# Kernel tuning notes

Hardware: AMD Instinct MI355X
Metric: run time of the kernel (lower is better)

## Reference

```python
"""One inference step (DEPTH = 2 layers) of a hybrid autoregressive decoder.

Each layer: one combined input projection whose columns are split between an
RWKV-7 head group (16 heads x 64) and a native-sparse-attention head group
(16 query heads x 64, 4 KV heads; compressed / selected / sliding-window
branches, each with its own K/V columns, merged by sigmoid gates). The two
group outputs are concatenated into one output projection, followed by DeepNorm
post-LayerNorm, then a PEER product-key expert channel mixer with DeepNorm
post-LayerNorm. No positional encoding (NoPE).

Inputs
  x_prompt     (BATCH, SEQ, D_MODEL)          prompt tokens, positions 0..SEQ-1
  x_sample     (DEC_BATCH, DEC_SEQ, D_MODEL)  new tokens at PAST_LEN..PAST_LEN+DEC_SEQ-1
  cache_cmp_kv (DEPTH, N_POOL, PAGE_SIZE, 2, NSA_KV_HEADS, HEAD_DIM) paged raw K/V rows, compressed branch
  cache_sel_kv (DEPTH, N_POOL, PAGE_SIZE, 2, NSA_KV_HEADS, HEAD_DIM) paged raw K/V rows, selected branch
  page_table   (DEC_BATCH, N_PAGES) int32, N_PAGES = PAST_LEN // PAGE_SIZE
  state_win_kv (DEPTH, DEC_BATCH, WIN_BUF, 2, NSA_KV_HEADS, HEAD_DIM) window K/V, WIN_BUF = min(WINDOW, PAST_LEN)
  state_rwkv   (DEPTH, DEC_BATCH, H_RWKV, HEAD_DIM, HEAD_DIM) RWKV-7 matrix state (value x key)
  state_shift  (DEPTH, DEC_BATCH, 1, RWKV_COLS) previous projected RWKV row (token-shift buffer)
  followed by the weights (leading DEPTH axis).
Output tuple
  y_prompt (BATCH, SEQ, D_MODEL), y_sample (DEC_BATCH, DEC_SEQ, D_MODEL),
  new_cmp_kv_prompt (DEPTH, BATCH, SEQ, 2, KVH, HD), new_sel_kv_prompt (same),
  new_win_kv_prompt (DEPTH, BATCH, WIN_BUF, 2, KVH, HD), new_rwkv_prompt (DEPTH, BATCH, H_RWKV, HD, HD),
  new_shift_prompt (DEPTH, BATCH, 1, RWKV_COLS),
  new_cmp_kv_sample (DEPTH, DEC_BATCH, DEC_SEQ, 2, KVH, HD), new_sel_kv_sample (same),
  new_win_kv_sample (DEPTH, DEC_BATCH, WIN_BUF, 2, KVH, HD), new_rwkv_sample (DEPTH, DEC_BATCH, H_RWKV, HD, HD),
  new_shift_sample (DEPTH, DEC_BATCH, 1, RWKV_COLS)
"""
import math
import jax, jax.numpy as jnp
from jax import lax

D_MODEL = 2048
BATCH = 4
SEQ = 2048
DEPTH = 2
DEC_BATCH = 8
DEC_SEQ = 4
PAST_LEN = 16384
PAGE_SIZE = 128

HEAD_DIM = 64
D_MIX = D_MODEL
D_RWKV = D_MIX // 2
D_NSA = D_MIX - D_RWKV
H_RWKV = D_RWKV // HEAD_DIM
H_NSA = D_NSA // HEAD_DIM
NSA_KV_HEADS = 4
NSA_GROUP = H_NSA // NSA_KV_HEADS
NSA_KV_COLS = NSA_KV_HEADS * HEAD_DIM
CMP_BLOCK = 32
SEL_BLOCK = 64
SEL_TOPN = 16
WINDOW = 512
Q_BLOCK = 128
W_LORA = 64
A_LORA = 64
G_LORA = 160
RWKV_COLS = 3 * D_RWKV + W_LORA + A_LORA + G_LORA
NSA_COLS = D_NSA + 6 * NSA_KV_COLS + 3 * H_NSA
IN_COLS = RWKV_COLS + NSA_COLS
P_HEADS = 8
N_KEYS = 128
N_EXPERTS = N_KEYS * N_KEYS
P_DKEY = 256
P_TOPK = 16
P_TOK_BLOCK = 128
LN_EPS = 1e-5
GN_EPS = 64e-5
DEEPNORM_ALPHA = (2 * DEPTH) ** 0.25
DEEPNORM_BETA = (8 * DEPTH) ** -0.25
FORCE_SCORE = 1e4
NEG_INF = -1e30


def layer_norm(x, g, b):
    xf = x.astype(jnp.float32)
    mu = xf.mean(-1, keepdims=True)
    var = jnp.mean(jnp.square(xf - mu), -1, keepdims=True)
    return ((xf - mu) * lax.rsqrt(var + LN_EPS) * g + b).astype(x.dtype)


def masked_softmax(s, mask):
    s = jnp.where(mask, s.astype(jnp.float32), NEG_INF)
    p = jax.nn.softmax(s, axis=-1)
    return jnp.where(mask, p, 0.0)


def rwkv_time_mix(xr, shift_prev, s0, p):
    B, T, _ = xr.shape
    dt = xr.dtype
    prev = jnp.concatenate([shift_prev.astype(dt), xr[:, :-1]], axis=1)
    xs = xr + p['rwkv_mu'] * (prev - xr)
    cuts = [D_RWKV, 2 * D_RWKV, 3 * D_RWKV, 3 * D_RWKV + W_LORA, 3 * D_RWKV + W_LORA + A_LORA]
    r, k, v, wl, al, gl = jnp.split(xs, cuts, axis=-1)
    w = -jax.nn.softplus(-(p['rwkv_w0'] + jnp.tanh(wl) @ p['rwkv_w2'])) - 0.5
    decay = jnp.exp(-jnp.exp(w))
    a = jax.nn.sigmoid(p['rwkv_a0'] + al @ p['rwkv_a2'])
    g = jax.nn.sigmoid(gl) @ p['rwkv_g2']
    hd = lambda t: t.reshape(B, T, H_RWKV, HEAD_DIM)
    kkf = hd(k * p['rwkv_k_k']).astype(jnp.float32)
    kk = (kkf * lax.rsqrt(jnp.maximum(jnp.sum(kkf * kkf, -1, keepdims=True), 1e-24))).astype(dt)
    k = k * (1.0 + (a - 1.0) * p['rwkv_k_a'])
    r, decay, k, v, a = hd(r), hd(decay), hd(k), hd(v), hd(a)

    def step(S, inp):
        r_t, d_t, k_t, v_t, kk_t, a_t = inp
        sk = jnp.einsum('bhvk,bhk->bhv', S, kk_t)
        S = (S * d_t[:, :, None, :] - sk[..., None] * (kk_t * a_t)[:, :, None, :]
             + v_t[..., None] * k_t[:, :, None, :])
        return S, jnp.einsum('bhvk,bhk->bhv', S, r_t)

    seq_first = lambda t: jnp.moveaxis(t, 1, 0)
    s_T, y = lax.scan(step, s0.astype(dt), (seq_first(r), seq_first(decay), seq_first(k),
                                            seq_first(v), seq_first(kk), seq_first(a)))
    y = jnp.moveaxis(y, 0, 1).astype(jnp.float32)
    mu = y.mean(-1, keepdims=True)
    var = jnp.mean(jnp.square(y - mu), -1, keepdims=True)
    yn = ((y - mu) * lax.rsqrt(var + GN_EPS)).reshape(B, T, D_RWKV) * p['rwkv_gn_g'] + p['rwkv_gn_b']
    bonus = jnp.sum(r * k * p['rwkv_r_k'], -1, keepdims=True) * v
    out = (yn.astype(dt) + bonus.reshape(B, T, D_RWKV)) * g
    return out, s_T, xr[:, -1:]


def nsa_mix(xn, past_cmp, past_sel, win_prefix, pos0, n_keep, cmp_w):
    B, T, _ = xn.shape
    dt = xn.dtype
    cuts = [D_NSA + i * NSA_KV_COLS for i in range(7)]
    q, kc, vc, ksl, vsl, kw, vw, gl = jnp.split(xn, cuts, axis=-1)
    kvh = lambda t: t.reshape(B, T, NSA_KV_HEADS, HEAD_DIM)
    new_cmp = jnp.stack([kvh(kc), kvh(vc)], axis=2)
    new_sel = jnp.stack([kvh(ksl), kvh(vsl)], axis=2)
    new_win = jnp.stack([kvh(kw), kvh(vw)], axis=2)
    L = past_cmp.shape[1] + T
    L_pad = -(-L // SEL_BLOCK) * SEL_BLOCK
    pad = lambda t: jnp.pad(t, ((0, 0), (0, L_pad - L), (0, 0), (0, 0), (0, 0)))
    full_cmp = pad(jnp.concatenate([past_cmp.astype(dt), new_cmp], axis=1))
    full_sel = pad(jnp.concatenate([past_sel.astype(dt), new_sel], axis=1))
    n_cmp = L_pad // CMP_BLOCK
    n_sel = L_pad // SEL_BLOCK
    cblk = full_cmp.reshape(B, n_cmp, CMP_BLOCK, 2, NSA_KV_HEADS, HEAD_DIM)
    kcb = jnp.einsum('bnlkd,l->bnkd', cblk[:, :, :, 0], cmp_w[0])
    vcb = jnp.einsum('bnlkd,l->bnkd', cblk[:, :, :, 1], cmp_w[1])
    sblk = full_sel.reshape(B, n_sel, SEL_BLOCK, 2, NSA_KV_HEADS, HEAD_DIM)
    ksb = jnp.transpose(sblk[:, :, :, 0], (0, 3, 1, 2, 4))
    vsb = jnp.transpose(sblk[:, :, :, 1], (0, 3, 1, 2, 4))
    n_prefix = win_prefix.shape[1]
    win_pad = jnp.concatenate([jnp.zeros((B, WINDOW, 2, NSA_KV_HEADS, HEAD_DIM), dt),
                               win_prefix.astype(dt), new_win], axis=1)
    q = q.reshape(B, T, NSA_KV_HEADS, NSA_GROUP, HEAD_DIM)
    gates = jax.nn.sigmoid(gl.reshape(B, T, NSA_KV_HEADS, NSA_GROUP, 3))
    qc = math.gcd(T, Q_BLOCK)
    n_chunks = T // qc
    top_n = min(SEL_TOPN, n_sel)
    scale = HEAD_DIM ** -0.5
    bi = jnp.arange(B)[:, None, None, None]
    hi = jnp.arange(NSA_KV_HEADS)[None, None, :, None]
    cmp_end = (jnp.arange(n_cmp) + 1) * CMP_BLOCK - 1
    blk = jnp.arange(n_sel)
    lw = WINDOW - 1 + qc
    jw = jnp.arange(lw)
    iw = jnp.arange(qc)

    def chunk(args):
        c, q_c, g_c = args
        qpos = pos0 + c * qc + jnp.arange(qc)
        q_c = q_c * scale
        s = jnp.einsum('bqkgd,bnkd->bqkgn', q_c, kcb)
        p_c = masked_softmax(s, (cmp_end[None, :] <= qpos[:, None])[None, :, None, None, :])
        o_cmp = jnp.einsum('bqkgn,bnkd->bqkgd', p_c.astype(dt), vcb)
        imp = p_c.sum(3).reshape(B, qc, NSA_KV_HEADS, n_sel, SEL_BLOCK // CMP_BLOCK).sum(-1)
        cur = (qpos // SEL_BLOCK)[None, :, None, None]
        forced = (blk == 0) | (blk == cur) | (blk == cur - 1)
        imp = jnp.where(blk > cur, -1.0, jnp.where(forced, FORCE_SCORE, imp))
        top_val, top_idx = lax.top_k(imp, top_n)
        k_g = ksb[bi, hi, top_idx]
        v_g = vsb[bi, hi, top_idx]
        s = jnp.einsum('bqkgd,bqknld->bqkgnl', q_c, k_g)
        kpos = top_idx[..., None] * SEL_BLOCK + jnp.arange(SEL_BLOCK)
        m = (top_val >= 0)[..., None] & (kpos <= qpos[None, :, None, None, None])
        p_s = masked_softmax(s.reshape(B, qc, NSA_KV_HEADS, NSA_GROUP, top_n * SEL_BLOCK),
                             m.reshape(B, qc, NSA_KV_HEADS, 1, top_n * SEL_BLOCK))
        o_sel = jnp.einsum('bqkgnl,bqknld->bqkgd',
                           p_s.reshape(B, qc, NSA_KV_HEADS, NSA_GROUP, top_n, SEL_BLOCK).astype(dt), v_g)
        start = n_prefix + c * qc + 1
        wkv = lax.dynamic_slice_in_dim(win_pad, start, lw, axis=1)
        s = jnp.einsum('bqkgd,bjkd->bqkgj', q_c, wkv[:, :, 0])
        m = ((jw[None, :] >= iw[:, None]) & (jw[None, :] <= iw[:, None] + WINDOW - 1)
             & (start + jw[None, :] >= WINDOW))
        p_w = masked_softmax(s, m[None, :, None, None, :])
        o_win = jnp.einsum('bqkgj,bjkd->bqkgd', p_w.astype(dt), wkv[:, :, 1])
        return g_c[..., 0:1] * o_cmp + g_c[..., 1:2] * o_sel + g_c[..., 2:3] * o_win

    chunks = lambda t: jnp.moveaxis(t.reshape(B, n_chunks, qc, *t.shape[2:]), 1, 0)
    out = lax.map(chunk, (jnp.arange(n_chunks), chunks(q), chunks(gates)))
    out = jnp.moveaxis(out, 0, 1).reshape(B, T, D_NSA)
    return out, new_cmp, new_sel, win_pad[:, -n_keep:]


def peer_ffn(x, wq, subkeys, u_tab, v_tab):
    B, T, D = x.shape
    n = B * T
    xt = x.reshape(n, D)
    q = (xt @ wq).reshape(n, P_HEADS, 2, P_DKEY // 2)
    s = jnp.einsum('nhcd,hckd->nhck', q, subkeys).astype(jnp.float32)
    hv, hix = lax.top_k(s, P_TOPK)
    cand = (hv[:, :, 0, :, None] + hv[:, :, 1, None, :]).reshape(n, P_HEADS, P_TOPK * P_TOPK)
    cand_e = (hix[:, :, 0, :, None] * N_KEYS + hix[:, :, 1, None, :]).reshape(n, P_HEADS, P_TOPK * P_TOPK)
    tv, tpos = lax.top_k(cand, P_TOPK)
    expert = jnp.take_along_axis(cand_e, tpos, axis=-1)
    gate = jax.nn.softmax(tv, axis=-1).astype(x.dtype)
    cb = math.gcd(n, P_TOK_BLOCK)

    def block(args):
        xb, eb, gb = args
        h = jax.nn.gelu(jnp.einsum('cd,chkd->chk', xb, u_tab[eb]), approximate=False)
        return jnp.einsum('chk,chkd->cd', gb * h, v_tab[eb])

    out = lax.map(block, (xt.reshape(n // cb, cb, D), expert.reshape(n // cb, cb, P_HEADS, P_TOPK),
                          gate.reshape(n // cb, cb, P_HEADS, P_TOPK)))
    return out.reshape(B, T, D)


def hybrid_layer(x, pos0, past_cmp, past_sel, win_prefix, shift_prev, rwkv_s0, n_keep, p):
    proj = x @ p['w_in']
    y_r, s_T, new_shift = rwkv_time_mix(proj[..., :RWKV_COLS], shift_prev, rwkv_s0, p)
    y_n, new_cmp, new_sel, new_win = nsa_mix(proj[..., RWKV_COLS:], past_cmp, past_sel, win_prefix,
                                             pos0, n_keep, p['nsa_cmp_w'])
    h = jnp.concatenate([y_r, y_n], axis=-1) @ p['w_out']
    x = layer_norm(DEEPNORM_ALPHA * x + h, p['ln1_g'], p['ln1_b'])
    f = peer_ffn(x, p['peer_wq'], p['peer_subkeys'], p['peer_u'], p['peer_v'])
    x = layer_norm(DEEPNORM_ALPHA * x + f, p['ln2_g'], p['ln2_b'])
    return x, (new_cmp, new_sel, new_win, s_T, new_shift)


def setup_inputs(seed: int = 0) -> dict:
    key = jax.random.key(seed)
    ks = jax.random.split(key, 40)
    n_pages = PAST_LEN // PAGE_SIZE
    n_used = DEC_BATCH * n_pages
    n_pool = n_used + n_used // 4
    win_buf = min(WINDOW, PAST_LEN)
    f32 = jnp.float32
    nrm = lambda k, shape, s: s * jax.random.normal(k, shape, f32)
    page_table = jax.random.permutation(ks[0], n_pool)[:n_used].reshape(DEC_BATCH, n_pages).astype(jnp.int32)
    kv_tail = (2, NSA_KV_HEADS, HEAD_DIM)
    return {
        'x_prompt': nrm(ks[1], (BATCH, SEQ, D_MODEL), 1.0),
        'x_sample': nrm(ks[2], (DEC_BATCH, DEC_SEQ, D_MODEL), 1.0),
        'cache_cmp_kv': nrm(ks[3], (DEPTH, n_pool, PAGE_SIZE) + kv_tail, 1.0),
        'cache_sel_kv': nrm(ks[4], (DEPTH, n_pool, PAGE_SIZE) + kv_tail, 1.0),
        'page_table': page_table,
        'state_win_kv': nrm(ks[5], (DEPTH, DEC_BATCH, win_buf) + kv_tail, 1.0),
        'state_rwkv': nrm(ks[6], (DEPTH, DEC_BATCH, H_RWKV, HEAD_DIM, HEAD_DIM), 0.3),
        'state_shift': nrm(ks[7], (DEPTH, DEC_BATCH, 1, RWKV_COLS), 1.0),
        'w_in': nrm(ks[8], (DEPTH, D_MODEL, IN_COLS), D_MODEL ** -0.5),
        'rwkv_mu': jax.random.uniform(ks[9], (DEPTH, RWKV_COLS), f32),
        'rwkv_w0': nrm(ks[10], (DEPTH, D_RWKV), 0.5) - 1.0,
        'rwkv_w2': nrm(ks[11], (DEPTH, W_LORA, D_RWKV), 0.5 * W_LORA ** -0.5),
        'rwkv_a0': nrm(ks[12], (DEPTH, D_RWKV), 0.5),
        'rwkv_a2': nrm(ks[13], (DEPTH, A_LORA, D_RWKV), 0.5 * A_LORA ** -0.5),
        'rwkv_g2': nrm(ks[14], (DEPTH, G_LORA, D_RWKV), G_LORA ** -0.5),
        'rwkv_k_k': 0.85 + nrm(ks[15], (DEPTH, D_RWKV), 0.05),
        'rwkv_k_a': 1.0 + nrm(ks[16], (DEPTH, D_RWKV), 0.05),
        'rwkv_r_k': nrm(ks[17], (DEPTH, H_RWKV, HEAD_DIM), 0.1),
        'rwkv_gn_g': 1.0 + nrm(ks[18], (DEPTH, D_RWKV), 0.01),
        'rwkv_gn_b': nrm(ks[19], (DEPTH, D_RWKV), 0.01),
        'nsa_cmp_w': (1.0 + nrm(ks[20], (DEPTH, 2, CMP_BLOCK), 0.1)) / CMP_BLOCK,
        'w_out': nrm(ks[21], (DEPTH, D_MIX, D_MODEL), DEEPNORM_BETA * D_MIX ** -0.5),
        'ln1_g': 1.0 + nrm(ks[22], (DEPTH, D_MODEL), 0.01),
        'ln1_b': nrm(ks[23], (DEPTH, D_MODEL), 0.01),
        'peer_wq': nrm(ks[24], (DEPTH, D_MODEL, P_HEADS * P_DKEY), D_MODEL ** -0.5),
        'peer_subkeys': nrm(ks[25], (DEPTH, P_HEADS, 2, N_KEYS, P_DKEY // 2), (P_DKEY // 2) ** -0.5),
        'peer_u': nrm(ks[26], (DEPTH, N_EXPERTS, D_MODEL), D_MODEL ** -0.5),
        'peer_v': nrm(ks[27], (DEPTH, N_EXPERTS, D_MODEL), DEEPNORM_BETA * P_HEADS ** -0.5),
        'ln2_g': 1.0 + nrm(ks[28], (DEPTH, D_MODEL), 0.01),
        'ln2_b': nrm(ks[29], (DEPTH, D_MODEL), 0.01),
    }


def reference(x_prompt, x_sample, cache_cmp_kv, cache_sel_kv, page_table, state_win_kv, state_rwkv,
              state_shift, w_in, rwkv_mu, rwkv_w0, rwkv_w2, rwkv_a0, rwkv_a2, rwkv_g2, rwkv_k_k,
              rwkv_k_a, rwkv_r_k, rwkv_gn_g, rwkv_gn_b, nsa_cmp_w, w_out, ln1_g, ln1_b, peer_wq,
              peer_subkeys, peer_u, peer_v, ln2_g, ln2_b):
    bp = x_prompt.shape[0]
    bs = x_sample.shape[0]
    dt = x_prompt.dtype
    n_pages = PAST_LEN // PAGE_SIZE
    past_len = n_pages * PAGE_SIZE
    n_keep = state_win_kv.shape[2]
    empty_kv = jnp.zeros((bp, 0, 2, NSA_KV_HEADS, HEAD_DIM), dt)
    zero_shift = jnp.zeros((bp, 1, RWKV_COLS), dt)
    zero_state = jnp.zeros((bp, H_RWKV, HEAD_DIM, HEAD_DIM), dt)
    yp, ys = x_prompt, x_sample
    st_p, st_s = [], []
    for l in range(DEPTH):
        p = {'w_in': w_in[l], 'rwkv_mu': rwkv_mu[l], 'rwkv_w0': rwkv_w0[l], 'rwkv_w2': rwkv_w2[l],
             'rwkv_a0': rwkv_a0[l], 'rwkv_a2': rwkv_a2[l], 'rwkv_g2': rwkv_g2[l],
             'rwkv_k_k': rwkv_k_k[l], 'rwkv_k_a': rwkv_k_a[l], 'rwkv_r_k': rwkv_r_k[l],
             'rwkv_gn_g': rwkv_gn_g[l], 'rwkv_gn_b': rwkv_gn_b[l], 'nsa_cmp_w': nsa_cmp_w[l],
             'w_out': w_out[l], 'ln1_g': ln1_g[l], 'ln1_b': ln1_b[l], 'peer_wq': peer_wq[l],
             'peer_subkeys': peer_subkeys[l], 'peer_u': peer_u[l], 'peer_v': peer_v[l],
             'ln2_g': ln2_g[l], 'ln2_b': ln2_b[l]}
        yp, sp = hybrid_layer(yp, 0, empty_kv, empty_kv, empty_kv, zero_shift, zero_state, n_keep, p)
        past_cmp = cache_cmp_kv[l, page_table].reshape(bs, past_len, 2, NSA_KV_HEADS, HEAD_DIM)
        past_sel = cache_sel_kv[l, page_table].reshape(bs, past_len, 2, NSA_KV_HEADS, HEAD_DIM)
        ys, ss = hybrid_layer(ys, past_len, past_cmp, past_sel, state_win_kv[l], state_shift[l],
                              state_rwkv[l], n_keep, p)
        st_p.append(sp)
        st_s.append(ss)
    stk = lambda sts, i: jnp.stack([s[i] for s in sts], axis=0)
    return (yp, ys, stk(st_p, 0), stk(st_p, 1), stk(st_p, 2), stk(st_p, 3), stk(st_p, 4),
            stk(st_s, 0), stk(st_s, 1), stk(st_s, 2), stk(st_s, 3), stk(st_s, 4))
```

## Files before the change

### kernel.hip

```cpp
#include <hip/hip_runtime.h>
#include <cstdio>
#include <cstdint>
namespace pg8 {
#define PG8_LAS __attribute__((address_space(3)))
typedef unsigned short bf16_t;
typedef short bf16x8 __attribute__((ext_vector_type(8)));
typedef float f32x4 __attribute__((ext_vector_type(4)));
typedef unsigned u32x4 __attribute__((ext_vector_type(4)));
constexpr int BM = 256, BK = 64, HALF = 128, HTB = HALF * BK * 2  , STAGE_BYTES = 8 * HTB, NXCD = 8, WGM = 8;

__host__ __device__ __forceinline__ int lds_byte(int r, int c) { const int st = (r >> 4) * 2 + (c >> 5), rr = r & 15, cc = c & 31, ob = rr * 64 + cc * 2; return st * 1024 + (ob ^ (((ob >> 9) & 1) << 5)); }
__host__ __device__ __forceinline__ void stage_rc(int b, int& R, int& C) { const int st = b / 1024, sb = b % 1024, swz = sb ^ (((sb >> 9) & 1) << 5); R = (st >> 1) * 16 + swz / 64; C = (st & 1) * 32 + (swz % 64) / 2; }
__host__ __device__ __forceinline__ int perm32(int rho) { const int n = rho >> 4, i = rho & 15; return 8 * (i >> 2) + 4 * n + (i & 3); }

struct Unit { int pm, pn; };
struct Gemm { const bf16_t* A; const bf16_t* Bt; int M, N, K; };

struct StaticOrder {
    int nM, nN, nwg, G, c;
    __host__ __device__ void init(int M, int N, int G_, int c_) { nM = M / BM; nN = N / BM; nwg = nM * nN; G = G_; c = c_; }
    __host__ __device__ bool next(int i, Unit& u) const {
        const long L = (long)i * G + c; if (L >= nwg) return false;
        int wgid = (int)L; { const int q = nwg / NXCD, r = nwg % NXCD, xcd = wgid % NXCD, off = wgid / NXCD; wgid = (xcd < r ? xcd * (q + 1) : r * (q + 1) + (xcd - r) * q) + off; }
        const int nig = WGM * nN, gid = wgid / nig, fm = gid * WGM, gsz = (nM - fm) < WGM ? (nM - fm) : WGM;
        u.pm = fm + ((wgid % nig) % gsz); u.pn = (wgid % nig) / gsz; return true;
    }
    __device__ __forceinline__ void a_ready(const Unit&) const {}
    __device__ __forceinline__ void done(const Unit&) const {}
};

__device__ __forceinline__ unsigned cvt_pk_bf16(float lo, float hi) { unsigned r; asm volatile("v_cvt_pk_bf16_f32 %0, %1, %2" : "=v"(r) : "v"(lo), "v"(hi)); return r; }
typedef float f32x2 __attribute__((ext_vector_type(2)));
struct EpiF32 {
    static constexpr bool PERM = false, AFTER_DRAIN = false;
    float* C; int ldc; const float* bias;
    __device__ __forceinline__ void operator()(const f32x4 (&acc)[2][2][4][2], const Unit& u, int wr, int wc, int fr, int fq) const {
        const int row0 = u.pm * BM + wr * 64 + fr, col0 = u.pn * BM + wc * 32 + 4 * fq;
        f32x4 bv[2][2];
#pragma unroll
        for (int bj = 0; bj < 2; ++bj)
#pragma unroll
            for (int n = 0; n < 2; ++n) bv[bj][n] = bias ? *(const f32x4*)(bias + col0 + bj * HALF + n * 16) : (f32x4){0.f, 0.f, 0.f, 0.f};
#pragma unroll
        for (int ai = 0; ai < 2; ++ai)
#pragma unroll
            for (int m = 0; m < 4; ++m) { float* rowp = C + (size_t)(row0 + ai * HALF + m * 16) * ldc + col0;
#pragma unroll
                for (int bj = 0; bj < 2; ++bj)
#pragma unroll
                    for (int n = 0; n < 2; ++n) *(f32x4*)(rowp + bj * HALF + n * 16) = acc[ai][bj][m][n] + bv[bj][n]; }
    }
};
template <class Epi, class Sched, bool ALIGN_EPI = false, bool SP2 = false>
__device__ __forceinline__ void gemm_phase(PG8_LAS unsigned char* lds, const Gemm g, const Sched& S, const Epi& E) {
    const int tid = threadIdx.x, wid = __builtin_amdgcn_readfirstlane(tid >> 6), lane = tid & 63, wr = wid >> 2, wc = wid & 3, fr = lane & 15, fq = lane >> 4;
    const int K = g.K, nt = K / BK;
    unsigned voffA[2], voffB[2];
#pragma unroll
    for (int i = 0; i < 2; ++i) { int R, C; stage_rc(tid * 16 + i * 8192, R, C); const int Rb = Epi::PERM ? ((R & ~31) + perm32(R & 31)) : R;
        voffA[i] = (unsigned)(R * K + C) * 2u; voffB[i] = (unsigned)(Rb * K + C) * 2u; }
    const size_t kstep = (size_t)(BK * 2);
    const size_t hstep = (size_t)HALF * K * 2;
    const size_t tstep = 2 * hstep;
    const unsigned ldsw = (unsigned)wid * 1024u;
    const int aoff = lds_byte(wr * 64 + fr, fq * 8), boff = lds_byte(wc * 32 + fr, fq * 8);
#define PG8_SA(b, h) (((b) * 2 + (h)) * HTB)
#define PG8_SB(b, h) ((4 + (b) * 2 + (h)) * HTB)
#define PG8_STAGE(bufoff, gbase, voff) do { _Pragma("unroll") for (int _i = 0; _i < 2; ++_i) \
        __builtin_amdgcn_global_load_lds((const unsigned*)((const char*)(gbase) + (voff)[_i]), (PG8_LAS unsigned*)(lds + (bufoff) + ldsw + _i * 8192), 16, 0, 0); } while (0)
#define PG8_LDA(dst, b, h) do { _Pragma("unroll") for (int m = 0; m < 4; ++m) _Pragma("unroll") for (int k = 0; k < 2; ++k) dst[m][k] = *(const PG8_LAS bf16x8*)(lds + PG8_SA(b, h) + aoff + m * 2048 + k * 1024); } while (0)
#define PG8_LDB(dst, b, h) do { _Pragma("unroll") for (int n = 0; n < 2; ++n) _Pragma("unroll") for (int k = 0; k < 2; ++k) dst[n][k] = *(const PG8_LAS bf16x8*)(lds + PG8_SB(b, h) + boff + n * 2048 + k * 1024); } while (0)
#define PG8_MMA(ai, bj, At, Bt) do { __builtin_amdgcn_s_setprio(1); _Pragma("unroll") for (int m = 0; m < 4; ++m) _Pragma("unroll") for (int n = 0; n < 2; ++n) _Pragma("unroll") for (int k = 0; k < 2; ++k) \
        acc[ai][bj][m][n] = __builtin_amdgcn_mfma_f32_16x16x32_bf16(Bt[n][k], At[m][k], acc[ai][bj][m][n], 0, 0, 0); __builtin_amdgcn_s_setprio(0); } while (0)
#define PG8_WAIT_V(n) asm volatile("s_waitcnt vmcnt(" #n ")" ::: "memory")
#define PG8_WAIT_L(n) asm volatile("s_waitcnt lgkmcnt(" #n ")" ::: "memory")
#define PG8_BAR __builtin_amdgcn_s_barrier()
#define PG8_SCHED __builtin_amdgcn_sched_barrier(0)
    Unit cur, nxt; int ui = 0;
    if (!S.next(0, cur)) return;
    f32x4 acc[2][2][4][2];
#pragma unroll
    for (int a = 0; a < 2; ++a)
#pragma unroll
        for (int b = 0; b < 2; ++b)
#pragma unroll
            for (int m = 0; m < 4; ++m)
#pragma unroll
                for (int n = 0; n < 2; ++n) acc[a][b][m][n] = (f32x4){0.f, 0.f, 0.f, 0.f};
    bf16x8 At[4][2], B0[2][2], B1[2][2];
    const char* cA = (const char*)g.A + (size_t)cur.pm * tstep; const char* cB = (const char*)g.Bt + (size_t)cur.pn * tstep;
    S.a_ready(cur);
    if constexpr (SP2) {
        PG8_STAGE(PG8_SB(0, 0), cB, voffB); PG8_STAGE(PG8_SB(0, 1), cB + hstep, voffB); PG8_STAGE(PG8_SA(0, 0), cA, voffA); PG8_STAGE(PG8_SA(0, 1), cA + hstep, voffA);
        if (wr == 1) PG8_BAR;
        PG8_WAIT_V(2); PG8_BAR;
        PG8_STAGE(PG8_SB(1, 0), cB + kstep, voffB); PG8_STAGE(PG8_SA(1, 0), cA + kstep, voffA); PG8_STAGE(PG8_SB(1, 1), cB + hstep + kstep, voffB);
        PG8_WAIT_V(6); PG8_BAR;
    } else {
        PG8_STAGE(PG8_SB(0, 0), cB, voffB); PG8_STAGE(PG8_SA(0, 0), cA, voffA); PG8_STAGE(PG8_SB(0, 1), cB + hstep, voffB); PG8_STAGE(PG8_SA(0, 1), cA + hstep, voffA);
        if (wr == 1) PG8_BAR;
        PG8_WAIT_V(4); PG8_BAR;
        PG8_STAGE(PG8_SB(1, 0), cB + kstep, voffB); PG8_STAGE(PG8_SA(1, 0), cA + kstep, voffA); PG8_STAGE(PG8_SB(1, 1), cB + hstep + kstep, voffB);
        PG8_WAIT_V(6); PG8_BAR;
    }
    for (;;) {
        const bool has_next = S.next(ui + 1, nxt);
        const char* nA = has_next ? (const char*)g.A + (size_t)nxt.pm * tstep : cA; const char* nB = has_next ? (const char*)g.Bt + (size_t)nxt.pn * tstep : cB;
        for (int t = 0; t < nt; t += 2) {
            const bool last = (t == nt - 2);
            const char* a1 = cA + (size_t)(t + 1) * kstep;
            const char* a2 = last ? nA : cA + (size_t)(t + 2) * kstep; const char* b2 = last ? nB : cB + (size_t)(t + 2) * kstep;
            const char* a3 = a2 + kstep; const char* b3 = b2 + kstep;
            if (last && has_next) S.a_ready(nxt);
            if constexpr (SP2) {
            PG8_LDB(B0, 0, 0); PG8_LDB(B1, 0, 1); PG8_SCHED; PG8_LDA(At, 0, 0); PG8_STAGE(PG8_SA(1, 1), a1 + hstep, voffA);
            PG8_WAIT_V(8); PG8_WAIT_L(0); PG8_BAR; PG8_MMA(0, 0, At, B0); PG8_MMA(0, 1, At, B1); PG8_BAR; PG8_SCHED;
            PG8_LDA(At, 0, 1); PG8_STAGE(PG8_SB(0, 0), b2, voffB); PG8_STAGE(PG8_SB(0, 1), b2 + hstep, voffB); PG8_STAGE(PG8_SA(0, 0), a2, voffA);
            PG8_WAIT_V(8); PG8_WAIT_L(0); PG8_BAR; PG8_MMA(1, 0, At, B0); PG8_MMA(1, 1, At, B1); PG8_BAR; PG8_SCHED;
            PG8_LDB(B0, 1, 0); PG8_LDB(B1, 1, 1); PG8_SCHED; PG8_LDA(At, 1, 0); PG8_STAGE(PG8_SA(0, 1), a2 + hstep, voffA);
            PG8_WAIT_V(8); PG8_WAIT_L(0); PG8_BAR; PG8_MMA(0, 0, At, B0); PG8_MMA(0, 1, At, B1); PG8_BAR; PG8_SCHED;
            PG8_LDA(At, 1, 1); PG8_STAGE(PG8_SB(1, 0), b3, voffB); PG8_STAGE(PG8_SB(1, 1), b3 + hstep, voffB); PG8_STAGE(PG8_SA(1, 0), a3, voffA);
            PG8_WAIT_V(8); PG8_WAIT_L(0); PG8_BAR; PG8_MMA(1, 0, At, B0); PG8_MMA(1, 1, At, B1); PG8_BAR; PG8_SCHED;
            } else {
            PG8_LDB(B0, 0, 0); PG8_SCHED; PG8_LDA(At, 0, 0); PG8_STAGE(PG8_SA(1, 1), a1 + hstep, voffA);
            PG8_WAIT_L(8); PG8_BAR; PG8_WAIT_L(0); PG8_MMA(0, 0, At, B0); PG8_BAR; PG8_SCHED;
            PG8_LDB(B1, 0, 1); PG8_STAGE(PG8_SB(0, 0), b2, voffB);
            PG8_BAR; PG8_WAIT_L(0); PG8_MMA(0, 1, At, B1); PG8_BAR;
            PG8_LDA(At, 0, 1); PG8_STAGE(PG8_SA(0, 0), a2, voffA);
            PG8_BAR; PG8_WAIT_L(0); PG8_MMA(1, 0, At, B0); PG8_BAR; PG8_SCHED;
            PG8_STAGE(PG8_SB(0, 1), b2 + hstep, voffB);
            PG8_WAIT_V(6); PG8_BAR; PG8_MMA(1, 1, At, B1); PG8_BAR;
            PG8_LDB(B0, 1, 0); PG8_SCHED; PG8_LDA(At, 1, 0); PG8_STAGE(PG8_SA(0, 1), a2 + hstep, voffA);
            PG8_WAIT_L(8); PG8_BAR; PG8_WAIT_L(0); PG8_MMA(0, 0, At, B0); PG8_BAR; PG8_SCHED;
            PG8_LDB(B1, 1, 1); PG8_STAGE(PG8_SB(1, 0), b3, voffB);
            PG8_BAR; PG8_WAIT_L(0); PG8_MMA(0, 1, At, B1); PG8_BAR;
            PG8_LDA(At, 1, 1); PG8_STAGE(PG8_SA(1, 0), a3, voffA);
            PG8_BAR; PG8_WAIT_L(0); PG8_MMA(1, 0, At, B0); PG8_BAR; PG8_SCHED;
            PG8_STAGE(PG8_SB(1, 1), b3 + hstep, voffB);
            PG8_WAIT_V(6); PG8_BAR; PG8_MMA(1, 1, At, B1); PG8_BAR;
            }
        }
        if constexpr (ALIGN_EPI) { if (wr == 0) PG8_BAR; }
        if constexpr (!Epi::AFTER_DRAIN) { E(acc, cur, wr, wc, fr, fq); S.done(cur); }
        if (!has_next) break;
#pragma unroll
        for (int a = 0; a < 2; ++a)
#pragma unroll
            for (int b = 0; b < 2; ++b)
#pragma unroll
                for (int m = 0; m < 4; ++m)
#pragma unroll
                    for (int n = 0; n < 2; ++n) acc[a][b][m][n] = (f32x4){0.f, 0.f, 0.f, 0.f};
        cur = nxt; cA = nA; cB = nB; ++ui;
        if constexpr (ALIGN_EPI) { if (wr == 1) PG8_BAR; }
    }
    PG8_WAIT_V(0);
    if constexpr (!ALIGN_EPI) { if (wr == 0) PG8_BAR; }
    PG8_BAR;
    if constexpr (Epi::AFTER_DRAIN) { E.fused(acc, cur, wr, wc, fr, fq, lds, wid, lane); S.done(cur); }
#undef PG8_SA
#undef PG8_SB
#undef PG8_STAGE
#undef PG8_LDA
#undef PG8_LDB
#undef PG8_MMA
#undef PG8_WAIT_V
#undef PG8_WAIT_L
#undef PG8_BAR
#undef PG8_SCHED
}
}
#define LAS __attribute__((address_space(3)))
#define XB_TMO      128
#define XB_XCNT(j)  (256  + 64 * (j))
#define XB_XSUB(j)  (1280 + 64 * (j))
#define XB_XGEN(j)  (2304 + 64 * (j))
#define XB_TOP      3328
#define XB_TOPGEN   3392
#define XCD_BAR_WORDS 3456
#define XB_SPIN_CAP (1u << 18)

__device__ __forceinline__ unsigned xb_ld(unsigned* p)              { return __hip_atomic_load(p, __ATOMIC_RELAXED, __HIP_MEMORY_SCOPE_AGENT); }
__device__ __forceinline__ unsigned xb_add(unsigned* p, unsigned v) { return __hip_atomic_fetch_add(p, v, __ATOMIC_RELAXED, __HIP_MEMORY_SCOPE_AGENT); }
__device__ __forceinline__ unsigned xb_xcc_id() { return (unsigned)__builtin_amdgcn_s_getreg((3 << 11) | 20) & 0xFu; }
#define XB_SPIN(cond, bar) do { unsigned _sp = 0; while (cond) { __builtin_amdgcn_s_sleep(1); \
    if ((++_sp & 255u) == 0u) { if (xb_ld(&(bar)[XB_TMO])) break; if (_sp > XB_SPIN_CAP) { atomicAdd(&(bar)[XB_TMO], 1u); break; } } } } while (0)

struct XcdBarrier {
    unsigned* bar; unsigned x;
    volatile LAS unsigned* st;
};

__device__ __forceinline__ XcdBarrier xcd_barrier_post(unsigned* bar, volatile LAS unsigned* st) {
    XcdBarrier b; b.bar = bar; b.x = xb_xcc_id(); b.st = st;
    if (threadIdx.x == 0) (void)xb_add(&bar[XB_XCNT(b.x)], 1u);
    return b;
}
__device__ __forceinline__ void xcd_barrier_complete(unsigned* bar, unsigned x, unsigned& nloc, unsigned& nx) {
    const unsigned G = gridDim.x * gridDim.y * gridDim.z;
    unsigned sum, cnt, mine, sp = 0u;
    for (;;) {
        sum = 0u; cnt = 0u; mine = 0u;
#pragma unroll
        for (unsigned j = 0; j < 16; ++j) { const unsigned c = xb_ld(&bar[XB_XCNT(j)]); sum += c; cnt += (c > 0u) ? 1u : 0u; mine = (j == x) ? c : mine; }
        if (sum == G) break;
        __builtin_amdgcn_s_sleep(1);
        if ((++sp & 255u) == 0u) { if (xb_ld(&bar[XB_TMO])) break; if (sp > XB_SPIN_CAP) { atomicAdd(&bar[XB_TMO], 1u); break; } }
    }
    nloc = mine > 0u ? mine : 1u; nx = cnt > 0u ? cnt : 1u;
}

__device__ __forceinline__ void xcd_barrier(const XcdBarrier& b) {
    asm volatile("s_waitcnt vmcnt(0)" ::: "memory");
    __syncthreads();
    if (threadIdx.x == 0) {
        unsigned* bar = b.bar;
        __builtin_amdgcn_s_waitcnt(0);
        unsigned nloc = b.st[0], nx = b.st[1];
        if (nloc == 0u) { xcd_barrier_complete(bar, b.x, nloc, nx); b.st[0] = nloc; b.st[1] = nx; }
        const unsigned old = xb_add(&bar[XB_XSUB(b.x)], 1u);
        const unsigned gen = old / nloc;
        if (old + 1u == (gen + 1u) * nloc) {
            __builtin_amdgcn_fence(__ATOMIC_RELEASE, "agent");
            asm volatile("s_waitcnt vmcnt(0)" ::: "memory");
            const unsigned og = xb_add(&bar[XB_TOP], 1u);
            const unsigned tg = og / nx;
            if (og + 1u == (tg + 1u) * nx) xb_add(&bar[XB_TOPGEN], 1u);
            else XB_SPIN(xb_ld(&bar[XB_TOPGEN]) == tg, bar);
            __builtin_amdgcn_fence(__ATOMIC_ACQUIRE, "agent");
            xb_add(&bar[XB_XGEN(b.x)], 1u);
            asm volatile("s_waitcnt vmcnt(0)" ::: "memory");
        } else {
            XB_SPIN(xb_ld(&bar[XB_XGEN(b.x)]) == gen, bar);
            __builtin_amdgcn_fence(__ATOMIC_ACQUIRE, "agent");
            asm volatile("s_waitcnt vmcnt(0)" ::: "memory");
        }
    }
    __syncthreads();
}

constexpr int NWAVES = 8, NTHREADS = 512;
constexpr int DM = 2048, NTP = 8192, NTS = 32, NT = 8224, MP = 8448;
constexpr int RW_COLS = 3360, Q_OFF = 3360, KC_OFF = 4384, KS_OFF = 4896, VS_OFF = 5152, KW_OFF = 5408, VW_OFF = 5664, GL_OFF = 5920, IN_COLS = 5968, PLD = 6144;
constexpr int NEXP = 16384, NPOOL = 1280;
constexpr float LN_EPS = 1e-5f, GN_EPS = 64e-5f, DN_ALPHA = 1.4142135623730951f;
constexpr float NEG_BIG = -1e30f;
constexpr size_t O_YP = 0, O_YS = O_YP + (size_t)NTP * DM, O_CMP_P = O_YS + (size_t)NTS * DM, O_SEL_P = O_CMP_P + (size_t)2 * NTP * 512, O_WIN_P = O_SEL_P + (size_t)2 * NTP * 512,
                 O_RW_P = O_WIN_P + (size_t)2 * 4 * 512 * 512, O_SH_P = O_RW_P + (size_t)2 * 4 * 16 * 4096, O_CMP_S = O_SH_P + (size_t)2 * 4 * RW_COLS, O_SEL_S = O_CMP_S + (size_t)2 * NTS * 512,
                 O_WIN_S = O_SEL_S + (size_t)2 * NTS * 512, O_RW_S = O_WIN_S + (size_t)2 * 8 * 512 * 512, O_SH_S = O_RW_S + (size_t)2 * 8 * 16 * 4096, O_END = O_SH_S + (size_t)2 * 8 * RW_COLS;
static_assert(O_END == 41630464, "output size");
constexpr size_t MiB = 1ull << 20;
constexpr size_t WS_CTL = 0, CTL_ZERO_BYTES = 1 * MiB;
constexpr size_t WS_WIN = 1 * MiB;
constexpr size_t WS_WOUT = WS_WIN + 48 * MiB;
constexpr size_t WS_W2 = WS_WOUT + 16 * MiB;
constexpr size_t WS_UB = WS_W2 + 16 * MiB;
constexpr size_t WS_VB = WS_UB + 64 * MiB;
constexpr size_t WS_USC = WS_VB + 64 * MiB;
constexpr size_t WS_XB = WS_USC + 1 * MiB;
constexpr size_t WS_X1B = WS_XB + 33 * MiB;
constexpr size_t WS_XF1 = WS_X1B + 33 * MiB;
constexpr size_t WS_X1F = WS_XF1 + 65 * MiB;
constexpr size_t WS_PROJ = WS_X1F + 65 * MiB;
constexpr size_t WS_SC = WS_PROJ + 99 * MiB;
constexpr size_t SC_STRIDE = 33 * MiB;
constexpr size_t WS_GG = WS_SC + 6 * SC_STRIDE;
constexpr size_t WS_BON = WS_GG + 33 * MiB;
constexpr size_t WS_MIX = WS_BON + 1 * MiB;
constexpr size_t WS_HS = WS_MIX + 33 * MiB;
constexpr size_t WS_KCB = WS_HS + 66 * MiB;
constexpr size_t WS_VCBT = WS_KCB + 512 * 1024;
constexpr size_t WS_VTS = WS_KCB + 1 * MiB;
constexpr size_t WS_VTW = WS_VTS + 4 * MiB;
constexpr size_t WS_KCBS = WS_VTW + 4 * MiB;
constexpr size_t WS_VCBS = WS_KCBS + 17 * MiB;
constexpr size_t WS_END = WS_VCBS + 17 * MiB;
constexpr int CW_BAR = 4096, CW_QUEUE = 8192;
constexpr int RING_BYTES = 131072, MISC_OFF = RING_BYTES + 320, LDS_BYTES = 147456;
constexpr int N_PHASES = 15;

typedef unsigned short bf16;
typedef unsigned v4u __attribute__((ext_vector_type(4)));
typedef unsigned v2u __attribute__((ext_vector_type(2)));
typedef float f32x4 __attribute__((ext_vector_type(4)));
typedef float f32x16 __attribute__((ext_vector_type(16)));
typedef short bf16x8 __attribute__((ext_vector_type(8)));
typedef float f32x2_t __attribute__((ext_vector_type(2)));
typedef __bf16 bf16x2_t __attribute__((ext_vector_type(2)));
#define LDS_WAIT() asm volatile("s_waitcnt lgkmcnt(0)" ::: "memory")
#define DI __device__ __forceinline__

DI unsigned pk2(float lo, float hi) { f32x2_t v = {lo, hi}; bf16x2_t b = __builtin_convertvector(v, bf16x2_t); return __builtin_bit_cast(unsigned, b); }
DI float bf2f(unsigned short u) { return __builtin_bit_cast(float, (unsigned)u << 16); }
DI float bflo(unsigned u) { return __builtin_bit_cast(float, u << 16); }
DI float bfhi(unsigned u) { return __builtin_bit_cast(float, u & 0xffff0000u); }
template <int CTRL> DI float dppf(float v) { return __builtin_bit_cast(float, __builtin_amdgcn_update_dpp(0, __builtin_bit_cast(int, v), CTRL, 0xF, 0xF, false)); }
DI float rdlane(float v, int l) { return __builtin_bit_cast(float, __builtin_amdgcn_readlane(__builtin_bit_cast(int, v), l)); }
DI float wave_sum(float v) {
    v += dppf<0xB1>(v); v += dppf<0x4E>(v); v += dppf<0x141>(v); v += dppf<0x140>(v);
    return (rdlane(v, 0) + rdlane(v, 16)) + (rdlane(v, 32) + rdlane(v, 48));
}
DI float wave_max(float v) {
    v = fmaxf(v, dppf<0xB1>(v)); v = fmaxf(v, dppf<0x4E>(v)); v = fmaxf(v, dppf<0x141>(v)); v = fmaxf(v, dppf<0x140>(v));
    return fmaxf(fmaxf(rdlane(v, 0), rdlane(v, 16)), fmaxf(rdlane(v, 32), rdlane(v, 48)));
}
DI float sigmoidf_(float x) { return 1.f / (1.f + expf(-x)); }
DI int crow(int reg, int h) { return (reg & 3) + 8 * (reg >> 2) + 4 * h; }

struct ArgsK { const float* in[30]; float* out; unsigned char* ws; int ph_lo, ph_hi, use_bar, pad; };
typedef __attribute__((address_space(4))) const ArgsK* kargp_t;
struct Ctx {
    float* out; unsigned char* ws;
    LAS unsigned char* lds; unsigned* ctl;
    int tid, lane, wave, G;
    DI const float* inp(int k) const { kargp_t p = (kargp_t)__builtin_amdgcn_kernarg_segment_ptr(); asm volatile("" : "+s"(p)); return p->in[k]; }
};
template <class T> DI T* wsp(const Ctx& C, size_t off) { return (T*)(C.ws + off); }

struct EpiInProj {
    static constexpr bool PERM = true, AFTER_DRAIN = false;
    bf16* P; float* out; int l;
    DI void operator()(const pg8::f32x4 (&acc)[2][2][4][2], const pg8::Unit& u, int wr, int wc, int fr, int fq) const {
        const int row0 = u.pm * 256 + wr * 64 + fr, col0 = u.pn * 256 + wc * 32 + 8 * fq;
#pragma unroll
        for (int bj = 0; bj < 2; ++bj) {
            const int colb = __builtin_amdgcn_readfirstlane(u.pn * 256 + wc * 32 + bj * 128);
            const int col = col0 + bj * 128;
            const int kind = colb < RW_COLS ? 1 : ((colb >= KC_OFF && colb < GL_OFF) ? 2 : 0);
            const int reg = (colb - KC_OFF) >> 9, cc = (col - KC_OFF) & 511;
#pragma unroll
            for (int ai = 0; ai < 2; ++ai)
#pragma unroll
                for (int m = 0; m < 4; ++m) {
                    const int row = row0 + ai * 128 + m * 16;
                    const pg8::f32x4 v0 = acc[ai][bj][m][0], v1 = acc[ai][bj][m][1];
                    v4u w; w.x = pk2(v0[0], v0[1]); w.y = pk2(v0[2], v0[3]); w.z = pk2(v1[0], v1[1]); w.w = pk2(v1[2], v1[3]);
                    *(v4u*)(P + (size_t)row * PLD + col) = w;
                    if (kind == 0 || row >= NT) continue;
                    unsigned off = 0xffffffffu;
                    if (row < NTP) { const int b = row >> 11, t = row & 2047;
                        if (kind == 1) { if (t == 2047) off = (unsigned)(O_SH_P + (size_t)(l * 4 + b) * RW_COLS + col); }
                        else if (reg == 0) off = (unsigned)(O_CMP_P + ((size_t)l * NTP + row) * 512 + cc);
                        else if (reg == 1) off = (unsigned)(O_SEL_P + ((size_t)l * NTP + row) * 512 + cc);
                        else if (t >= 1536) off = (unsigned)(O_WIN_P + ((size_t)(l * 4 + b) * 512 + (t - 1536)) * 512 + cc);
                    } else { const int j = row - NTP, b = j >> 2, t = j & 3;
                        if (kind == 1) { if (t == 3) off = (unsigned)(O_SH_S + (size_t)(l * 8 + b) * RW_COLS + col); }
                        else if (reg == 0) off = (unsigned)(O_CMP_S + ((size_t)l * NTS + j) * 512 + cc);
                        else if (reg == 1) off = (unsigned)(O_SEL_S + ((size_t)l * NTS + j) * 512 + cc);
                        else off = (unsigned)(O_WIN_S + ((size_t)(l * 8 + b) * 512 + 508 + t) * 512 + cc);
                    }
                    if (off != 0xffffffffu) { *(pg8::f32x4*)(out + off) = v0; *(pg8::f32x4*)(out + off + 4) = v1; }
                }
        }
    }
};

DI void transpose_item(const float* W, int K, int N, int Npad, bf16* WT, LAS float* scr, int item, int lane) {
    const int nblk = Npad / 32, kb = item / nblk, nb = item % nblk, k0 = 64 * kb, n0 = 32 * nb;
#pragma unroll 8
    for (int i = 0; i < 32; ++i) { const int kk = 2 * i + (lane >> 5), n = n0 + (lane & 31); scr[kk * 33 + (lane & 31)] = n < N ? W[(size_t)(k0 + kk) * N + n] : 0.f; }
    LDS_WAIT(); asm volatile("" ::: "memory");
    const int c = lane & 7;
#pragma unroll
    for (int j = 0; j < 4; ++j) { const int n = (lane >> 3) + 8 * j; const LAS float* s = scr + (8 * c) * 33 + n;
        v4u o; o.x = pk2(s[0 * 33], s[1 * 33]); o.y = pk2(s[2 * 33], s[3 * 33]); o.z = pk2(s[4 * 33], s[5 * 33]); o.w = pk2(s[6 * 33], s[7 * 33]);
        *(v4u*)(WT + (size_t)(n0 + n) * K + k0 + 8 * c) = o; }
    LDS_WAIT(); asm volatile("" ::: "memory");
}

constexpr int P0_NT = 2048, P0_NW2 = 2048, P0_NTAB = 8192, P0_NX = 2056, P0_NCC = 2048, P0_NWP = 508;
constexpr int P0_ITEMS = P0_NT + P0_NW2 + P0_NTAB + P0_NX + P0_NCC + P0_NWP;

DI void p0_prologue(const Ctx& C) {
    const int tid = C.tid, lane = C.lane, wave = C.wave;
    for (int it = blockIdx.x; it < P0_ITEMS; it += C.G) {
        int r = it;
        if (r < P0_NTAB) {
            const int row = r * 8 + wave;
            const float* src = (row < 32768 ? C.inp(26) : C.inp(27)) + (size_t)(row & 32767) * DM;
            unsigned char* dst = C.ws + (row < 32768 ? WS_UB : WS_VB) + (size_t)(row & 32767) * DM;
            f32x4 v[8]; float am = 0.f;
#pragma unroll
            for (int k = 0; k < 2; ++k)
#pragma unroll
                for (int q = 0; q < 4; ++q) { v[4 * k + q] = ((const f32x4*)src)[4 * lane + 256 * k + q];
                    am = fmaxf(am, fmaxf(fmaxf(fabsf(v[4 * k + q][0]), fabsf(v[4 * k + q][1])), fmaxf(fabsf(v[4 * k + q][2]), fabsf(v[4 * k + q][3])))); }
            am = wave_max(am);
            const float sc = am > 0.f ? am * (1.f / 256.f) : 1.f, inv = 1.f / sc;
#pragma unroll
            for (int k = 0; k < 2; ++k) { v4u o;
#pragma unroll
                for (int q = 0; q < 4; ++q) { const f32x4 x = v[4 * k + q] * inv; int p = __builtin_amdgcn_cvt_pk_fp8_f32(x[0], x[1], 0, false); p = __builtin_amdgcn_cvt_pk_fp8_f32(x[2], x[3], p, true); o[q] = (unsigned)p; }
                ((v4u*)dst)[lane + 64 * k] = o; }
            if (lane == 0) wsp<float>(C, WS_USC)[row] = sc;
            continue;
        }
        r -= P0_NTAB;
        if (r < P0_NCC) {
            const int l = r >> 10, b = (r >> 7) & 7, pi = r & 127;
            const int pid = ((const int*)C.inp(4))[b * 128 + pi];
            const float* src = C.inp(2) + ((size_t)(l * NPOOL + pid) * 128) * 512 + tid;
            const int kv = tid >> 8, kvh = (tid >> 6) & 3, d = tid & 63;
            const float* w = C.inp(20) + (l * 2 + kv) * 32;
            float acc[4] = {0.f, 0.f, 0.f, 0.f};
#pragma unroll
            for (int q = 0; q < 4; ++q)
#pragma unroll 8
                for (int rr = 0; rr < 32; ++rr) acc[q] += w[rr] * src[(size_t)(32 * q + rr) * 512];
            float* dst = wsp<float>(C, kv ? WS_VCBS : WS_KCBS) + ((size_t)((l * 8 + b) * 4 + kvh) * 512 + 4 * pi) * 64 + d;
#pragma unroll
            for (int q = 0; q < 4; ++q) dst[q * 64] = acc[q];
            continue;
        }
        r -= P0_NCC;
        if (r < P0_NT) {
            const int l = r >> 10, w8 = (r & 1023) * 8 + wave;
            LAS float* scr = (LAS float*)(C.lds + wave * 16384);
            if (w8 < 6144) transpose_item(C.inp(8) + (size_t)l * DM * IN_COLS, DM, IN_COLS, PLD, wsp<bf16>(C, WS_WIN) + (size_t)l * PLD * DM, scr, w8, lane);
            else transpose_item(C.inp(21) + (size_t)l * DM * DM, DM, DM, DM, wsp<bf16>(C, WS_WOUT) + (size_t)l * DM * DM, scr, w8 - 6144, lane);
            continue;
        }
        r -= P0_NT;
        if (r < P0_NW2) {
            const int l = r >> 10, hc = (r >> 6) & 15, kb = r & 63;
            LAS float* SK = (LAS float*)C.lds;
            LAS float* WQ = (LAS float*)(C.lds + 128 * 129 * 4);
            __syncthreads();
            const float* sk = C.inp(25) + ((size_t)l * 16 + hc) * 16384;
            for (int i = tid; i < 16384; i += NTHREADS) SK[(i >> 7) * 129 + (i & 127)] = sk[i];
            const float* wq = C.inp(24) + (size_t)l * DM * DM + (size_t)(kb * 32) * DM + hc * 128;
            for (int i = tid; i < 4096; i += NTHREADS) WQ[i] = wq[(size_t)(i >> 7) * DM + (i & 127)];
            __syncthreads();
            const int k = tid & 127, rq = tid >> 7;
            float acc[8];
#pragma unroll
            for (int j = 0; j < 8; ++j) acc[j] = 0.f;
            for (int d = 0; d < 128; d += 4) {
                const float s0 = SK[k * 129 + d], s1 = SK[k * 129 + d + 1], s2 = SK[k * 129 + d + 2], s3 = SK[k * 129 + d + 3];
#pragma unroll
                for (int j = 0; j < 8; ++j) { const f32x4 w = *(const LAS f32x4*)(WQ + (rq * 8 + j) * 128 + d); acc[j] += s0 * w[0] + s1 * w[1] + s2 * w[2] + s3 * w[3]; }
            }
            v4u o; o.x = pk2(acc[0], acc[1]); o.y = pk2(acc[2], acc[3]); o.z = pk2(acc[4], acc[5]); o.w = pk2(acc[6], acc[7]);
            *(v4u*)(wsp<bf16>(C, WS_W2) + (size_t)l * DM * DM + (size_t)(hc * 128 + k) * DM + kb * 32 + rq * 8) = o;
            continue;
        }
        r -= P0_NW2;
        if (r < P0_NX) {
            const size_t e0 = (size_t)r * 8192 + tid * 16;
            const float* src = e0 < (size_t)NTP * DM ? C.inp(0) + e0 : C.inp(1) + (e0 - (size_t)NTP * DM);
            const f32x4* s4 = (const f32x4*)src;
            const f32x4 a = s4[0], b = s4[1], c = s4[2], d = s4[3];
            v4u o0, o1; o0.x = pk2(a[0], a[1]); o0.y = pk2(a[2], a[3]); o0.z = pk2(b[0], b[1]); o0.w = pk2(b[2], b[3]);
            o1.x = pk2(c[0], c[1]); o1.y = pk2(c[2], c[3]); o1.z = pk2(d[0], d[1]); o1.w = pk2(d[2], d[3]);
            v4u* d4 = (v4u*)(wsp<bf16>(C, WS_XB) + e0); d4[0] = o0; d4[1] = o1;
            continue;
        }
        r -= P0_NX;
        {
            const size_t i0 = (size_t)r * 8192 + tid * 16;
            const size_t lb = i0 / 260096, rem = i0 % 260096;
            const f32x4* s4 = (const f32x4*)(C.inp(5) + lb * 262144 + 2048 + rem);
            f32x4* d4 = (f32x4*)(C.out + O_WIN_S + lb * 262144 + rem);
            const f32x4 a = s4[0], b = s4[1], c = s4[2], d = s4[3];
            d4[0] = a; d4[1] = b; d4[2] = c; d4[3] = d;
        }
    }
    __syncthreads();
}

constexpr int PB_NRW = 1028, PB_NPOOL = 256, PB_NVT = 1024, PB_ITEMS = PB_NRW + PB_NPOOL + PB_NVT;
DI float softplusf_(float x) { return x > 20.f ? x : log1pf(expf(x)); }

DI void rwkv_pre_item(const Ctx& C, int l, int item) {
    const int tid = C.tid, lane = C.lane, wave = C.wave;
    LAS float* XS = (LAS float*)C.lds;
    LAS float* ACT = (LAS float*)(C.lds + 8 * RW_COLS * 4);
    const bf16* P = wsp<bf16>(C, WS_PROJ);
    const int m0 = item * 8;
    __syncthreads();
    for (int idx = tid; idx < 8 * 420; idx += NTHREADS) {
        const int j = idx / 420, col = (idx % 420) * 8, m = m0 + j;
        const v4u cu = *(const v4u*)(P + (size_t)m * PLD + col);
        float cur[8] = {bflo(cu.x), bfhi(cu.x), bflo(cu.y), bfhi(cu.y), bflo(cu.z), bfhi(cu.z), bflo(cu.w), bfhi(cu.w)};
        float prev[8];
        int t; const float* sh = nullptr;
        if (m < NTP) t = m & 2047; else { const int jj = m - NTP; t = jj & 3; sh = C.inp(7) + (size_t)(l * 8 + (jj >> 2)) * RW_COLS + col; }
        if (t > 0) { const v4u pu = *(const v4u*)(P + (size_t)(m - 1) * PLD + col);
            prev[0] = bflo(pu.x); prev[1] = bfhi(pu.x); prev[2] = bflo(pu.y); prev[3] = bfhi(pu.y); prev[4] = bflo(pu.z); prev[5] = bfhi(pu.z); prev[6] = bflo(pu.w); prev[7] = bfhi(pu.w);
        } else if (sh) {
#pragma unroll
            for (int e = 0; e < 8; ++e) prev[e] = sh[e];
        } else {
#pragma unroll
            for (int e = 0; e < 8; ++e) prev[e] = 0.f;
        }
        const float* mu = C.inp(9) + (size_t)l * RW_COLS + col;
#pragma unroll
        for (int e = 0; e < 8; ++e) XS[j * RW_COLS + col + e] = cur[e] + mu[e] * (prev[e] - cur[e]);
    }
    __syncthreads();
    for (int idx = tid; idx < 8 * 288; idx += NTHREADS) {
        const int j = idx / 288, a = idx % 288; const float x = XS[j * RW_COLS + 3072 + a];
        ACT[a * 8 + j] = a < 64 ? tanhf(x) : (a < 128 ? x : sigmoidf_(x));
    }
    __syncthreads();
    float wp[2][8], ap[2][8], gp[2][8];
#pragma unroll
    for (int s = 0; s < 2; ++s)
#pragma unroll
        for (int j = 0; j < 8; ++j) { wp[s][j] = 0.f; ap[s][j] = 0.f; gp[s][j] = 0.f; }
    const float* w2 = C.inp(11) + (size_t)l * 64 * 1024 + tid;
    const float* a2 = C.inp(13) + (size_t)l * 64 * 1024 + tid;
    const float* g2 = C.inp(14) + (size_t)l * 160 * 1024 + tid;
#pragma unroll 4
    for (int kk = 0; kk < 64; ++kk) {
        const float wa = w2[kk * 1024], wb = w2[kk * 1024 + 512];
        const f32x4 t0 = *(const LAS f32x4*)(ACT + kk * 8), t1 = *(const LAS f32x4*)(ACT + kk * 8 + 4);
#pragma unroll
        for (int j = 0; j < 4; ++j) { wp[0][j] += t0[j] * wa; wp[1][j] += t0[j] * wb; wp[0][4 + j] += t1[j] * wa; wp[1][4 + j] += t1[j] * wb; }
    }
#pragma unroll 4
    for (int kk = 0; kk < 64; ++kk) {
        const float wa = a2[kk * 1024], wb = a2[kk * 1024 + 512];
        const f32x4 t0 = *(const LAS f32x4*)(ACT + (64 + kk) * 8), t1 = *(const LAS f32x4*)(ACT + (64 + kk) * 8 + 4);
#pragma unroll
        for (int j = 0; j < 4; ++j) { ap[0][j] += t0[j] * wa; ap[1][j] += t0[j] * wb; ap[0][4 + j] += t1[j] * wa; ap[1][4 + j] += t1[j] * wb; }
    }
#pragma unroll 4
    for (int kk = 0; kk < 160; ++kk) {
        const float wa = g2[kk * 1024], wb = g2[kk * 1024 + 512];
        const f32x4 t0 = *(const LAS f32x4*)(ACT + (128 + kk) * 8), t1 = *(const LAS f32x4*)(ACT + (128 + kk) * 8 + 4);
#pragma unroll
        for (int j = 0; j < 4; ++j) { gp[0][j] += t0[j] * wa; gp[1][j] += t0[j] * wb; gp[0][4 + j] += t1[j] * wa; gp[1][4 + j] += t1[j] * wb; }
    }
    float* SC = wsp<float>(C, WS_SC); constexpr size_t SS = SC_STRIDE / 4;
    float* GG = wsp<float>(C, WS_GG); float* BON = wsp<float>(C, WS_BON);
#pragma unroll
    for (int s = 0; s < 2; ++s) {
        const int c = tid + 512 * s, head = wave + 8 * s;
        const float w0v = C.inp(10)[l * 1024 + c], a0v = C.inp(12)[l * 1024 + c], kkv = C.inp(15)[l * 1024 + c], kav = C.inp(16)[l * 1024 + c], rkv = C.inp(17)[l * 1024 + c];
#pragma unroll
        for (int j = 0; j < 8; ++j) {
            const size_t m = m0 + j;
            const float z = w0v + wp[s][j];
            const float w = -softplusf_(-z) - 0.5f;
            const float dec = expf(-expf(w));
            const float a = sigmoidf_(a0v + ap[s][j]);
            const float rr = XS[j * RW_COLS + c], k = XS[j * RW_COLS + 1024 + c], v = XS[j * RW_COLS + 2048 + c];
            const float kkr = k * kkv;
            const float ss = wave_sum(kkr * kkr);
            const float kk = kkr * (1.f / sqrtf(fmaxf(ss, 1e-24f)));
            const float km = k * (1.f + (a - 1.f) * kav);
            const float bon = wave_sum(rr * km * rkv);
            SC[0 * SS + m * 1024 + c] = kk; SC[1 * SS + m * 1024 + c] = dec; SC[2 * SS + m * 1024 + c] = kk * a; SC[3 * SS + m * 1024 + c] = km; SC[4 * SS + m * 1024 + c] = rr; SC[5 * SS + m * 1024 + c] = v;
            GG[m * 1024 + c] = gp[s][j];
            if (lane == 0) BON[m * 16 + head] = bon;
        }
    }
}

DI void phase_b(const Ctx& C, int l) {
    const int tid = C.tid;
    const bf16* P = wsp<bf16>(C, WS_PROJ);
    for (int it = blockIdx.x; it < PB_ITEMS; it += C.G) {
        int r = it;
        if (r < PB_NRW) { rwkv_pre_item(C, l, r); continue; }
        r -= PB_NRW;
        if (r < PB_NPOOL) {
            const int b = r >> 6, n = r & 63, kv = tid >> 8, kvh = (tid >> 6) & 3, d = tid & 63;
            const float* src = C.out + O_CMP_P + ((size_t)l * NTP + b * 2048 + 32 * n) * 512 + tid;
            const float* w = C.inp(20) + (l * 2 + kv) * 32;
            float acc = 0.f;
#pragma unroll 8
            for (int rr = 0; rr < 32; ++rr) acc += w[rr] * src[(size_t)rr * 512];
            const unsigned short hb = (unsigned short)(pk2(acc, 0.f) & 0xffffu);
            if (kv == 0) wsp<bf16>(C, WS_KCB)[((size_t)(b * 4 + kvh) * 64 + n) * 64 + d] = hb;
            else wsp<bf16>(C, WS_VCBT)[((size_t)(b * 4 + kvh) * 64 + d) * 64 + n] = hb;
            continue;
        }
        r -= PB_NPOOL;
        {
            const int which = r >> 9, b = (r >> 7) & 3, kvh = (r >> 5) & 3, tb = r & 31, d = tid & 63, tq = tid >> 6;
            const bf16* src = P + (size_t)(b * 2048 + 64 * tb + 8 * tq) * PLD + (which ? VW_OFF : VS_OFF) + kvh * 64 + d;
            unsigned short e[8];
#pragma unroll
            for (int i = 0; i < 8; ++i) e[i] = src[(size_t)i * PLD];
            v4u o; o.x = e[0] | ((unsigned)e[1] << 16); o.y = e[2] | ((unsigned)e[3] << 16); o.z = e[4] | ((unsigned)e[5] << 16); o.w = e[6] | ((unsigned)e[7] << 16);
            *(v4u*)(wsp<bf16>(C, which ? WS_VTW : WS_VTS) + ((size_t)(b * 4 + kvh) * 64 + d) * 2048 + 64 * tb + 8 * tq) = o;
        }
    }
    __syncthreads();
}

DI void scan_head(const Ctx& C, int l, int row0, int T, int h, const float* S0, float* Sout) {
    const int tid = C.tid, lane = C.lane, wave = C.wave;
    LAS float* STG = (LAS float*)C.lds;
    LAS float* YB = (LAS float*)(C.lds + 6 * 32 * 64 * 4);
    const float* SC = wsp<float>(C, WS_SC); constexpr size_t SS = SC_STRIDE / 4;
    const float* GG = wsp<float>(C, WS_GG); const float* BON = wsp<float>(C, WS_BON);
    bf16* MIX = wsp<bf16>(C, WS_MIX);
    const int r = 8 * wave + (lane >> 3), cg = lane & 7;
    float S[8];
    if (S0) { const f32x4 a = *(const f32x4*)(S0 + r * 64 + 8 * cg), b = *(const f32x4*)(S0 + r * 64 + 8 * cg + 4);
#pragma unroll
        for (int i = 0; i < 4; ++i) { S[i] = a[i]; S[4 + i] = b[i]; } }
    else {
#pragma unroll
        for (int i = 0; i < 8; ++i) S[i] = 0.f; }
    const int nch = (T + 31) >> 5;
    f32x4 pf[6];
#define SCAN_PREFETCH(cc) do { _Pragma("unroll") for (int k = 0; k < 6; ++k) { const int idx = tid + 512 * k, v6 = idx >> 9, rem = idx & 511, st = rem >> 4, f4 = rem & 15, step = (cc) * 32 + st; \
        pf[k] = step < T ? *(const f32x4*)(SC + v6 * SS + (size_t)(row0 + step) * 1024 + h * 64 + f4 * 4) : (f32x4){0.f, 0.f, 0.f, 0.f}; } } while (0)
    SCAN_PREFETCH(0);
    const float gng = C.inp(18)[l * 1024 + h * 64 + lane], gnb = C.inp(19)[l * 1024 + h * 64 + lane];
    for (int c = 0; c < nch; ++c) {
        __syncthreads();
#pragma unroll
        for (int k = 0; k < 6; ++k) ((LAS f32x4*)STG)[tid + 512 * k] = pf[k];
        __syncthreads();
        if (c + 1 < nch) SCAN_PREFETCH(c + 1);
        const int nst = (T - c * 32) < 32 ? (T - c * 32) : 32;
        for (int st = 0; st < nst; ++st) {
            const LAS f32x4* q = (const LAS f32x4*)STG + st * 16 + 2 * cg;
            const f32x4 k0 = q[0 * 512], k1 = q[0 * 512 + 1], d0 = q[1 * 512], d1 = q[1 * 512 + 1], b0 = q[2 * 512], b1 = q[2 * 512 + 1], m0 = q[3 * 512], m1 = q[3 * 512 + 1], r0 = q[4 * 512], r1 = q[4 * 512 + 1];
            const float vv = STG[(5 * 32 + st) * 64 + r];
            float sk = S[0] * k0[0];
#pragma unroll
            for (int i = 1; i < 4; ++i) sk += S[i] * k0[i];
#pragma unroll
            for (int i = 0; i < 4; ++i) sk += S[4 + i] * k1[i];
            sk += __shfl_xor(sk, 1); sk += __shfl_xor(sk, 2); sk += __shfl_xor(sk, 4);
#pragma unroll
            for (int i = 0; i < 4; ++i) { S[i] = S[i] * d0[i] + (vv * m0[i] - sk * b0[i]); S[4 + i] = S[4 + i] * d1[i] + (vv * m1[i] - sk * b1[i]); }
            float y = S[0] * r0[0];
#pragma unroll
            for (int i = 1; i < 4; ++i) y += S[i] * r0[i];
#pragma unroll
            for (int i = 0; i < 4; ++i) y += S[4 + i] * r1[i];
            y += __shfl_xor(y, 1); y += __shfl_xor(y, 2); y += __shfl_xor(y, 4);
            if (cg == 0) YB[st * 64 + r] = y;
        }
        __syncthreads();
#pragma unroll
        for (int qq = 0; qq < 4; ++qq) {
            const int st = wave * 4 + qq;
            if (st < nst) {
                const size_t m = (size_t)row0 + c * 32 + st;
                const float y = YB[st * 64 + lane];
                const float mean = wave_sum(y) * (1.f / 64.f);
                const float dv = y - mean;
                const float var = wave_sum(dv * dv) * (1.f / 64.f);
                const float yn = dv * (1.f / sqrtf(var + GN_EPS)) * gng + gnb;
                const float o = (yn + BON[m * 16 + h] * STG[(5 * 32 + st) * 64 + lane]) * GG[m * 1024 + h * 64 + lane];
                MIX[m * DM + h * 64 + lane] = (unsigned short)(pk2(o, 0.f) & 0xffffu);
            }
        }
    }
#undef SCAN_PREFETCH
    { f32x4 a, b;
#pragma unroll
        for (int i = 0; i < 4; ++i) { a[i] = S[i]; b[i] = S[4 + i]; }
        *(f32x4*)(Sout + r * 64 + 8 * cg) = a; *(f32x4*)(Sout + r * 64 + 8 * cg + 4) = b; }
}

#define MFMA32(a, b, c) __builtin_amdgcn_mfma_f32_32x32x16_bf16((a), (b), (c), 0, 0, 0)
DI bf16x8 pack8(const f32x16& p, int s) {
    v4u o; o.x = pk2(p[8 * s], p[8 * s + 1]); o.y = pk2(p[8 * s + 2], p[8 * s + 3]); o.z = pk2(p[8 * s + 4], p[8 * s + 5]); o.w = pk2(p[8 * s + 6], p[8 * s + 7]);
    return __builtin_bit_cast(bf16x8, o);
}
DI bf16x8 ld_vt(const bf16* p) {
    const v2u a = *(const v2u*)p, b = *(const v2u*)(p + 8);
    v4u o; o.x = a.x; o.y = a.y; o.z = b.x; o.w = b.y; return __builtin_bit_cast(bf16x8, o);
}
#define ATT_TILE(KROW_PTR, VT_PTR0, VT_PTR1, VALID_EXPR) do { \
        f32x16 a_ = zero16; \
        _Pragma("unroll") for (int s = 0; s < 4; ++s) { const bf16x8 kf = *(const bf16x8*)((KROW_PTR) + 16 * s + 8 * hi); a_ = MFMA32(kf, qf[s], a_); } \
        float tm = NEG_BIG; \
        _Pragma("unroll") for (int i = 0; i < 16; ++i) { const int key = key0 + crow(i, hi); const bool ok = (VALID_EXPR); a_[i] = ok ? a_[i] * 0.125f : NEG_BIG; tm = fmaxf(tm, a_[i]); } \
        tm = fmaxf(tm, __shfl_xor(tm, 32)); \
        const float mn = fmaxf(mrun, tm); const float sc_ = expf(mrun - mn); \
        float ps = 0.f; \
        _Pragma("unroll") for (int i = 0; i < 16; ++i) { const float p_ = a_[i] > -1e29f ? expf(a_[i] - mn) : 0.f; a_[i] = p_; ps += p_; } \
        ps += __shfl_xor(ps, 32); \
        lrun = lrun * sc_ + ps; mrun = mn; \
        _Pragma("unroll") for (int i = 0; i < 16; ++i) { oa[0][i] *= sc_; oa[1][i] *= sc_; } \
        _Pragma("unroll") for (int s = 0; s < 2; ++s) { const bf16x8 pb = pack8(a_, s); \
            oa[0] = MFMA32(ld_vt((VT_PTR0) + 16 * s + 4 * hi), pb, oa[0]); oa[1] = MFMA32(ld_vt((VT_PTR1) + 16 * s + 4 * hi), pb, oa[1]); } \
    } while (0)

DI void nsa_prompt_unit(const Ctx& C, int l, int b, int kvh, int qt) {
    const int tid = C.tid, lane = C.lane, wave = C.wave;
    const int g = wave & 3, th = wave >> 2, q = lane & 31, hi = lane >> 5;
    LAS float* IMP = (LAS float*)C.lds;
    LAS float* IMPV = (LAS float*)(C.lds + 65536);
    LAS unsigned* SELM = (LAS unsigned*)(C.lds + 65536 + 8192);
    const bf16* P = wsp<bf16>(C, WS_PROJ);
    const int tok = qt * 64 + th * 32 + q;
    const size_t m = (size_t)b * 2048 + tok;
    const int bk = b * 4 + kvh, head = kvh * 4 + g;
    f32x16 zero16;
#pragma unroll
    for (int i = 0; i < 16; ++i) zero16[i] = 0.f;
    bf16x8 qf[4];
#pragma unroll
    for (int s = 0; s < 4; ++s) qf[s] = *(const bf16x8*)(P + m * PLD + Q_OFF + head * 64 + 16 * s + 8 * hi);
    f32x16 out0 = zero16, out1 = zero16;
    const float g0 = sigmoidf_(bf2f(P[m * PLD + GL_OFF + head * 3 + 0])), g1 = sigmoidf_(bf2f(P[m * PLD + GL_OFF + head * 3 + 1])), g2 = sigmoidf_(bf2f(P[m * PLD + GL_OFF + head * 3 + 2]));
    __syncthreads();
    {
        const bf16* KCB = wsp<bf16>(C, WS_KCB) + (size_t)bk * 4096;
        const bf16* VCBT = wsp<bf16>(C, WS_VCBT) + (size_t)bk * 4096;
        f32x16 sc[2];
        const int nvalid = (tok + 1) >> 5;
        float mx = NEG_BIG;
#pragma unroll
        for (int tile = 0; tile < 2; ++tile) {
            f32x16 a_ = zero16;
#pragma unroll
            for (int s = 0; s < 4; ++s) { const bf16x8 kf = *(const bf16x8*)(KCB + (size_t)(tile * 32 + q) * 64 + 16 * s + 8 * hi); a_ = MFMA32(kf, qf[s], a_); }
#pragma unroll
            for (int i = 0; i < 16; ++i) { const int n = tile * 32 + crow(i, hi); a_[i] = n < nvalid ? a_[i] * 0.125f : NEG_BIG; mx = fmaxf(mx, a_[i]); }
            sc[tile] = a_;
        }
        mx = fmaxf(mx, __shfl_xor(mx, 32));
        float sum = 0.f;
#pragma unroll
        for (int tile = 0; tile < 2; ++tile)
#pragma unroll
            for (int i = 0; i < 16; ++i) { const float p_ = sc[tile][i] > -1e29f ? expf(sc[tile][i] - mx) : 0.f; sc[tile][i] = p_; sum += p_; }
        sum += __shfl_xor(sum, 32);
        const float inv = nvalid > 0 ? 1.f / sum : 0.f;
        f32x16 oc0 = zero16, oc1 = zero16;
#pragma unroll
        for (int tile = 0; tile < 2; ++tile) {
#pragma unroll
            for (int i = 0; i < 16; ++i) sc[tile][i] *= inv;
#pragma unroll
            for (int i4 = 0; i4 < 4; ++i4) { f32x4 v = {sc[tile][4 * i4], sc[tile][4 * i4 + 1], sc[tile][4 * i4 + 2], sc[tile][4 * i4 + 3]};
                *(LAS f32x4*)(IMP + ((size_t)(g * 64 + th * 32 + q)) * 64 + tile * 32 + 8 * i4 + 4 * hi) = v; }
#pragma unroll
            for (int s = 0; s < 2; ++s) { const bf16x8 pb = pack8(sc[tile], s);
                oc0 = MFMA32(ld_vt(VCBT + (size_t)q * 64 + tile * 32 + 16 * s + 4 * hi), pb, oc0);
                oc1 = MFMA32(ld_vt(VCBT + (size_t)(32 + q) * 64 + tile * 32 + 16 * s + 4 * hi), pb, oc1); }
        }
#pragma unroll
        for (int i = 0; i < 16; ++i) { out0[i] = g0 * oc0[i]; out1[i] = g0 * oc1[i]; }
    }
    __syncthreads();
    {
        const int tokl = tid >> 3, jq = tid & 7;
        float v[4];
#pragma unroll
        for (int e = 0; e < 4; ++e) v[e] = 0.f;
#pragma unroll
        for (int gg = 0; gg < 4; ++gg) { const f32x4 a = *(const LAS f32x4*)(IMP + (size_t)(gg * 64 + tokl) * 64 + 8 * jq), bq = *(const LAS f32x4*)(IMP + (size_t)(gg * 64 + tokl) * 64 + 8 * jq + 4);
            v[0] += a[0] + a[1]; v[1] += a[2] + a[3]; v[2] += bq[0] + bq[1]; v[3] += bq[2] + bq[3]; }
        const int cur = qt;
#pragma unroll
        for (int e = 0; e < 4; ++e) { const int j = 4 * jq + e; const bool forced = (j == 0) | (j == cur) | (j == cur - 1); v[e] = j > cur ? -1.f : (forced ? 1e4f : v[e]); }
        *(LAS f32x4*)(IMPV + tokl * 32 + 4 * jq) = (f32x4){v[0], v[1], v[2], v[3]};
        __syncthreads();
        int rank[4] = {0, 0, 0, 0};
#pragma unroll
        for (int jj4 = 0; jj4 < 8; ++jj4) { const f32x4 o = *(const LAS f32x4*)(IMPV + tokl * 32 + 4 * jj4);
#pragma unroll
            for (int u = 0; u < 4; ++u) { const int jp = 4 * jj4 + u; const float ov = o[u];
#pragma unroll
                for (int e = 0; e < 4; ++e) { const int j = 4 * jq + e; rank[e] += (ov > v[e] || (ov == v[e] && jp < j)) ? 1 : 0; } } }
        unsigned bits = 0;
#pragma unroll
        for (int e = 0; e < 4; ++e) if (rank[e] < 16 && v[e] >= 0.f) bits |= 1u << (4 * jq + e);
        bits |= __shfl_xor(bits, 1); bits |= __shfl_xor(bits, 2); bits |= __shfl_xor(bits, 4);
        if (jq == 0) SELM[tokl] = bits;
        __syncthreads();
    }
    const unsigned selm = SELM[th * 32 + q];
    {
        const bf16* VT = wsp<bf16>(C, WS_VTS) + (size_t)bk * 64 * 2048;
        f32x16 oa[2] = {zero16, zero16}; float mrun = NEG_BIG, lrun = 0.f;
        for (int j = 0; j <= qt; ++j) {
            const bool mine = (selm >> j) & 1u;
            if (!__any(mine)) continue;
#pragma unroll
            for (int tile = 0; tile < 2; ++tile) {
                const int key0 = j * 64 + tile * 32;
                ATT_TILE(P + ((size_t)b * 2048 + key0 + q) * PLD + KS_OFF + kvh * 64, VT + (size_t)q * 2048 + key0, VT + (size_t)(32 + q) * 2048 + key0, (mine && key <= tok));
            }
        }
        const float il = g1 / lrun;
#pragma unroll
        for (int i = 0; i < 16; ++i) { out0[i] += il * oa[0][i]; out1[i] += il * oa[1][i]; }
    }
    {
        const bf16* VT = wsp<bf16>(C, WS_VTW) + (size_t)bk * 64 * 2048;
        f32x16 oa[2] = {zero16, zero16}; float mrun = NEG_BIG, lrun = 0.f;
        for (int j = (qt > 8 ? qt - 8 : 0); j <= qt; ++j) {
#pragma unroll
            for (int tile = 0; tile < 2; ++tile) {
                const int key0 = j * 64 + tile * 32;
                ATT_TILE(P + ((size_t)b * 2048 + key0 + q) * PLD + KW_OFF + kvh * 64, VT + (size_t)q * 2048 + key0, VT + (size_t)(32 + q) * 2048 + key0, (key <= tok && key + 511 >= tok));
            }
        }
        const float il = g2 / lrun;
#pragma unroll
        for (int i = 0; i < 16; ++i) { out0[i] += il * oa[0][i]; out1[i] += il * oa[1][i]; }
    }
    bf16* MIX = wsp<bf16>(C, WS_MIX) + m * DM + 1024 + head * 64;
#pragma unroll
    for (int i4 = 0; i4 < 4; ++i4) {
        v2u o; o.x = pk2(out0[4 * i4], out0[4 * i4 + 1]); o.y = pk2(out0[4 * i4 + 2], out0[4 * i4 + 3]); *(v2u*)(MIX + 8 * i4 + 4 * hi) = o;
        o.x = pk2(out1[4 * i4], out1[4 * i4 + 1]); o.y = pk2(out1[4 * i4 + 2], out1[4 * i4 + 3]); *(v2u*)(MIX + 32 + 8 * i4 + 4 * hi) = o;
    }
}

template <class RowFn> DI void samp_block(const RowFn& rowptr, int nvalid, int kvh, const LAS float* QS, LAS float* PWw, int lane, float (&M)[4], float (&L)[4], float (&O)[4]) {
    float s[4] = {0.f, 0.f, 0.f, 0.f};
    const bool ok = lane < nvalid;
    if (ok) {
        const f32x4* kr = (const f32x4*)(rowptr(lane) + kvh * 64);
#pragma unroll 4
        for (int d4 = 0; d4 < 16; ++d4) { const f32x4 kq = kr[d4];
#pragma unroll
            for (int g = 0; g < 4; ++g) { const f32x4 qq = *(const LAS f32x4*)(QS + g * 64 + 4 * d4); s[g] += kq[0] * qq[0] + kq[1] * qq[1] + kq[2] * qq[2] + kq[3] * qq[3]; } }
    }
    float mb[4], lb[4];
#pragma unroll
    for (int g = 0; g < 4; ++g) { const float sv = ok ? s[g] : NEG_BIG; mb[g] = wave_max(sv); const float p = ok ? expf(sv - mb[g]) : 0.f; lb[g] = wave_sum(p); PWw[g * 64 + lane] = p; }
    LDS_WAIT(); asm volatile("" ::: "memory");
    float ob[4] = {0.f, 0.f, 0.f, 0.f};
    for (int r = 0; r < nvalid; ++r) { const float vv = rowptr(r)[256 + kvh * 64 + lane];
#pragma unroll
        for (int g = 0; g < 4; ++g) ob[g] += PWw[g * 64 + r] * vv; }
    LDS_WAIT(); asm volatile("" ::: "memory");
#pragma unroll
    for (int g = 0; g < 4; ++g) { const float mn = fmaxf(M[g], mb[g]); const float a = expf(M[g] - mn), bsc = expf(mb[g] - mn); L[g] = L[g] * a + lb[g] * bsc; O[g] = O[g] * a + ob[g] * bsc; M[g] = mn; }
}
DI float samp_combine(LAS float* WST, int tid, int lane, int wave, const float (&M)[4], const float (&L)[4], const float (&O)[4]) {
    __syncthreads();
#pragma unroll
    for (int g = 0; g < 4; ++g) { WST[wave * 264 + 8 + g * 64 + lane] = O[g]; if (lane == 0) { WST[wave * 264 + g] = M[g]; WST[wave * 264 + 4 + g] = L[g]; } }
    __syncthreads();
    float res = 0.f;
    if (tid < 256) { const int g = tid >> 6, d = tid & 63; float mm = NEG_BIG;
#pragma unroll
        for (int w = 0; w < 8; ++w) mm = fmaxf(mm, WST[w * 264 + g]);
        float ll = 0.f, oo = 0.f;
#pragma unroll
        for (int w = 0; w < 8; ++w) { const float e = expf(WST[w * 264 + g] - mm); ll += WST[w * 264 + 4 + g] * e; oo += WST[w * 264 + 8 + g * 64 + d] * e; }
        res = oo / ll; }
    return res;
}

DI void nsa_sample_item(const Ctx& C, int l, int b, int t, int kvh) {
    const int tid = C.tid, lane = C.lane, wave = C.wave;
    LAS float* F = (LAS float*)C.lds;
    LAS float *QS = F, *PC = F + 256, *IMPS = F + 2304, *RED = F + 2624, *RED2 = F + 2688, *OCP = F + 2752, *PW = F + 4800, *WST = F + 6848;
    LAS int* SELB = (LAS int*)(F + 2560);
    const bf16* P = wsp<bf16>(C, WS_PROJ);
    const size_t m = (size_t)NTP + b * 4 + t;
    __syncthreads();
    if (tid < 256) QS[tid] = bf2f(P[m * PLD + Q_OFF + kvh * 256 + tid]) * 0.125f;
    __syncthreads();
    float ocmp = 0.f;
    {
        const float* KC = wsp<float>(C, WS_KCBS) + ((size_t)((l * 8 + b) * 4 + kvh) * 512) * 64;
        const float* VC = wsp<float>(C, WS_VCBS) + ((size_t)((l * 8 + b) * 4 + kvh) * 512) * 64;
        float s[4] = {0.f, 0.f, 0.f, 0.f};
        const f32x4* kr = (const f32x4*)(KC + (size_t)tid * 64);
#pragma unroll 4
        for (int d4 = 0; d4 < 16; ++d4) { const f32x4 kq = kr[d4];
#pragma unroll
            for (int g = 0; g < 4; ++g) { const f32x4 qq = *(const LAS f32x4*)(QS + g * 64 + 4 * d4); s[g] += kq[0] * qq[0] + kq[1] * qq[1] + kq[2] * qq[2] + kq[3] * qq[3]; } }
#pragma unroll
        for (int g = 0; g < 4; ++g) { const float wm = wave_max(s[g]); if (lane == 0) RED[wave * 4 + g] = wm; }
        __syncthreads();
        float p[4];
#pragma unroll
        for (int g = 0; g < 4; ++g) { float mm = RED[g];
#pragma unroll
            for (int w = 1; w < 8; ++w) mm = fmaxf(mm, RED[w * 4 + g]);
            p[g] = expf(s[g] - mm); const float ws = wave_sum(p[g]); if (lane == 0) RED2[wave * 4 + g] = ws; }
        __syncthreads();
#pragma unroll
        for (int g = 0; g < 4; ++g) { float tot = 0.f;
#pragma unroll
            for (int w = 0; w < 8; ++w) tot += RED2[w * 4 + g];
            PC[g * 512 + tid] = p[g] / tot; }
        __syncthreads();
        if (tid < 256) IMPS[tid] = (PC[2 * tid] + PC[2 * tid + 1]) + (PC[512 + 2 * tid] + PC[512 + 2 * tid + 1]) + (PC[1024 + 2 * tid] + PC[1024 + 2 * tid + 1]) + (PC[1536 + 2 * tid] + PC[1536 + 2 * tid + 1]);
        { const int d = tid & 63, nq = tid >> 6; float acc[4] = {0.f, 0.f, 0.f, 0.f};
#pragma unroll 4
            for (int n = nq * 64; n < nq * 64 + 64; ++n) { const float vv = VC[(size_t)n * 64 + d];
#pragma unroll
                for (int g = 0; g < 4; ++g) acc[g] += PC[g * 512 + n] * vv; }
#pragma unroll
            for (int g = 0; g < 4; ++g) OCP[(nq * 4 + g) * 64 + d] = acc[g]; }
        __syncthreads();
        if (tid < 256) { const int g = tid >> 6, d = tid & 63;
#pragma unroll
            for (int nq = 0; nq < 8; ++nq) ocmp += OCP[(nq * 4 + g) * 64 + d];
            const int j = tid;
            if (j >= 1 && j <= 254) { const float v = IMPS[j]; int rank = 0;
                for (int jp = 1; jp <= 254; ++jp) { const float ov = IMPS[jp]; rank += (ov > v || (ov == v && jp < j)) ? 1 : 0; }
                if (rank < 13) SELB[rank] = j; }
            if (tid == 0) { SELB[13] = 0; SELB[14] = 255; SELB[15] = 256; }
        }
        __syncthreads();
    }
    float osel;
    {
        float M[4] = {NEG_BIG, NEG_BIG, NEG_BIG, NEG_BIG}, L[4] = {0.f, 0.f, 0.f, 0.f}, O[4] = {0.f, 0.f, 0.f, 0.f};
        const int* pt = (const int*)C.inp(4) + b * 128;
        for (int bi = 0; bi < 2; ++bi) {
            const int jb = __builtin_amdgcn_readfirstlane(SELB[2 * wave + bi]);
            if (jb < 256) { const int pid = pt[jb >> 1];
                const float* base = C.inp(3) + ((size_t)(l * NPOOL + pid) * 128 + (jb & 1) * 64) * 512;
                samp_block([&](int r) { return base + (size_t)r * 512; }, 64, kvh, QS, PW + wave * 256, lane, M, L, O);
            } else { const float* base = C.out + O_SEL_S + ((size_t)l * NTS + b * 4) * 512;
                samp_block([&](int r) { return base + (size_t)r * 512; }, t + 1, kvh, QS, PW + wave * 256, lane, M, L, O); }
        }
        osel = samp_combine(WST, tid, lane, wave, M, L, O);
    }
    float owin;
    {
        float M[4] = {NEG_BIG, NEG_BIG, NEG_BIG, NEG_BIG}, L[4] = {0.f, 0.f, 0.f, 0.f}, O[4] = {0.f, 0.f, 0.f, 0.f};
        const float* pre = C.inp(5) + (size_t)(l * 8 + b) * 262144;
        const float* nw = C.out + O_WIN_S + ((size_t)(l * 8 + b) * 512 + 508) * 512;
        samp_block([&](int r) { const int p = t + 1 + 64 * wave + r; return p <= 511 ? pre + (size_t)p * 512 : nw + (size_t)(p - 512) * 512; }, 64, kvh, QS, PW + wave * 256, lane, M, L, O);
        owin = samp_combine(WST, tid, lane, wave, M, L, O);
    }
    if (tid < 256) { const int g = tid >> 6, d = tid & 63, head = kvh * 4 + g;
        const float g0 = sigmoidf_(bf2f(P[m * PLD + GL_OFF + head * 3 + 0])), g1 = sigmoidf_(bf2f(P[m * PLD + GL_OFF + head * 3 + 1])), g2 = sigmoidf_(bf2f(P[m * PLD + GL_OFF + head * 3 + 2]));
        const float o = g0 * ocmp + g1 * osel + g2 * owin;
        wsp<bf16>(C, WS_MIX)[m * DM + 1024 + head * 64 + d] = (unsigned short)(pk2(o, 0.f) & 0xffffu); }
}

#ifndef C_MASK
#define C_MASK 7
#endif
constexpr int PC_SCAN_P = 64, PC_ATT_P = 512, PC_ATT_S = 128, PC_SCAN_S = 128, PC_ITEMS = PC_SCAN_P + PC_ATT_P + PC_ATT_S + PC_SCAN_S;
DI void phase_c(const Ctx& C0, int l) {
    LAS int* slot = (LAS int*)(C0.lds + MISC_OFF + 64);
    for (;;) {
        __syncthreads();
        if (C0.tid == 0) *slot = (int)atomicAdd(C0.ctl + CW_QUEUE + 64 * l, 1u);
        __syncthreads();
        int it = *slot;
        if (it >= PC_ITEMS) break;
        Ctx K = C0; { asm volatile("" : "+s"(K.ws), "+s"(K.out)); int t_ = K.tid; asm volatile("" : "+v"(t_)); K.tid = t_; K.lane = t_ & 63; K.wave = __builtin_amdgcn_readfirstlane(t_ >> 6); }
        const Ctx& C = K;
        if (it < PC_SCAN_P || it >= PC_SCAN_P + PC_ATT_P + PC_ATT_S) {
            int row0, T, h; const float* S0; float* So;
            if (it < PC_SCAN_P) { const int b = it >> 4; h = it & 15; row0 = b * 2048; T = 2048; S0 = nullptr; So = C.out + O_RW_P + ((size_t)(l * 4 + b) * 16 + h) * 4096; }
            else { const int u = it - (PC_SCAN_P + PC_ATT_P + PC_ATT_S), b = u >> 4; h = u & 15; row0 = NTP + b * 4; T = 4; S0 = C.inp(6) + ((size_t)(l * 8 + b) * 16 + h) * 4096; So = C.out + O_RW_S + ((size_t)(l * 8 + b) * 16 + h) * 4096; }
#if (C_MASK & 1)
            scan_head(C, l, row0, T, h, S0, So);
#endif
        } else if (it < PC_SCAN_P + PC_ATT_P) {
            const int u = it - PC_SCAN_P, qt = 31 - (u >> 4), bk = u & 15;
#if (C_MASK & 2)
            nsa_prompt_unit(C, l, bk >> 2, bk & 3, qt);
#endif
        } else {
            const int u = it - (PC_SCAN_P + PC_ATT_P);
#if (C_MASK & 4)
            nsa_sample_item(C, l, u >> 4, (u >> 2) & 3, u & 3);
#endif
        }
    }
    __syncthreads();
}

DI const float* xin_row(const Ctx& C, int l, size_t m) {
    if (l == 0) return m < (size_t)NTP ? C.inp(0) + m * DM : C.inp(1) + (m - NTP) * DM;
    return wsp<float>(C, WS_XF1) + m * DM;
}
DI void phase_e(const Ctx& C, int l) {
    const int lane = C.lane;
    const float* H = wsp<float>(C, WS_HS);
    float* X1F = wsp<float>(C, WS_X1F); bf16* X1B = wsp<bf16>(C, WS_X1B);
    const float* gw = C.inp(22) + (size_t)l * DM; const float* bw = C.inp(23) + (size_t)l * DM;
    for (int m = blockIdx.x * NWAVES + C.wave; m < NT; m += C.G * NWAVES) {
        const f32x4* xr = (const f32x4*)xin_row(C, l, m) + lane; const f32x4* hr = (const f32x4*)(H + (size_t)m * DM) + lane;
        f32x4 v[8]; float s = 0.f;
#pragma unroll
        for (int j = 0; j < 8; ++j) { v[j] = xr[64 * j] * DN_ALPHA + hr[64 * j]; s += (v[j][0] + v[j][1]) + (v[j][2] + v[j][3]); }
        const float mean = wave_sum(s) * (1.f / DM); float s2 = 0.f;
#pragma unroll
        for (int j = 0; j < 8; ++j) { v[j] = v[j] - mean; s2 += (v[j][0] * v[j][0] + v[j][1] * v[j][1]) + (v[j][2] * v[j][2] + v[j][3] * v[j][3]); }
        const float rstd = 1.f / sqrtf(wave_sum(s2) * (1.f / DM) + LN_EPS);
#pragma unroll
        for (int j = 0; j < 8; ++j) { const f32x4 gg = ((const f32x4*)gw)[lane + 64 * j], bb = ((const f32x4*)bw)[lane + 64 * j];
            const f32x4 o = v[j] * rstd * gg + bb;
            ((f32x4*)(X1F + (size_t)m * DM))[lane + 64 * j] = o;
            v2u p; p.x = pk2(o[0], o[1]); p.y = pk2(o[2], o[3]); ((v2u*)(X1B + (size_t)m * DM))[lane + 64 * j] = p; }
    }
}

DI float gelu_erf(float x) { return 0.5f * x * (1.f + erff(x * 0.70710678118654752f)); }
DI unsigned fkey(float f) { const unsigned u = __builtin_bit_cast(unsigned, f); return u ^ ((unsigned)((int)u >> 31) | 0x80000000u); }
DI int mbcnt64(unsigned long long m) { return __builtin_amdgcn_mbcnt_hi((unsigned)(m >> 32), __builtin_amdgcn_mbcnt_lo((unsigned)m, 0)); }
template <int NV, bool LANE_MAJOR> DI void top16(const unsigned (&key)[NV], bool (&sel)[NV], int (&pos)[NV]) {
    unsigned thr = 0u; bool exact = false;
    for (int bit = 31; bit >= 0; --bit) {
        const unsigned cand = thr | (1u << bit);
        int cnt = 0;
#pragma unroll
        for (int v = 0; v < NV; ++v) cnt += __builtin_popcountll(__ballot(key[v] >= cand));
        if (cnt >= 16) { thr = cand; if (cnt == 16) { exact = true; break; } }
    }
    unsigned long long sm[NV];
    if (exact) {
#pragma unroll
        for (int v = 0; v < NV; ++v) { sel[v] = key[v] >= thr; sm[v] = __ballot(sel[v]); }
    } else {
        unsigned long long eq[NV]; int ngt = 0;
#pragma unroll
        for (int v = 0; v < NV; ++v) { ngt += __builtin_popcountll(__ballot(key[v] > thr)); eq[v] = __ballot(key[v] == thr); }
        const int need = 16 - ngt;
#pragma unroll
        for (int v = 0; v < NV; ++v) { int rk;
            if (LANE_MAJOR) { rk = 0;
#pragma unroll
                for (int w = 0; w < NV; ++w) { rk += mbcnt64(eq[w]); if (w < v) rk += (int)((eq[w] >> (threadIdx.x & 63)) & 1ull); } }
            else { rk = mbcnt64(eq[v]);
#pragma unroll
                for (int w = 0; w < NV; ++w) if (w < v) rk += __builtin_popcountll(eq[w]); }
            sel[v] = key[v] > thr || (key[v] == thr && rk < need); sm[v] = __ballot(sel[v]); }
    }
    int base = 0;
#pragma unroll
    for (int v = 0; v < NV; ++v) { pos[v] = base + mbcnt64(sm[v]); base += __builtin_popcountll(sm[v]); }
}
typedef float f32x2v __attribute__((ext_vector_type(2)));
DI void phase_g(const Ctx& C, int l) {
    const int tid = C.tid, lane = C.lane, wave = C.wave;
    LAS float* FACC = (LAS float*)C.lds;
    LAS float* RED = (LAS float*)(C.lds + 65536);
    LAS float* WL = (LAS float*)(C.lds + 65536 + 256 + wave * 512);
    LAS int* WLi = (LAS int*)WL;
    const float* Sc = wsp<float>(C, WS_HS);
    const float* X1F = wsp<float>(C, WS_X1F);
    const unsigned char* UB = C.ws + WS_UB + (size_t)l * NEXP * DM; const unsigned char* VB = C.ws + WS_VB + (size_t)l * NEXP * DM;
    const float* USC = wsp<float>(C, WS_USC) + (size_t)l * NEXP; const float* VSC = USC + 2 * NEXP;
    const float* gw = C.inp(28) + (size_t)l * DM; const float* bw = C.inp(29) + (size_t)l * DM;
    for (int m = blockIdx.x; m < NT; m += C.G) {
        const float* sr = Sc + (size_t)m * DM + wave * 256;
        const float a0 = sr[lane], a1 = sr[64 + lane], b0 = sr[128 + lane], b1 = sr[192 + lane];
        { const unsigned k0[2] = {fkey(a0), fkey(a1)}; bool s0[2]; int p0[2]; top16<2, false>(k0, s0, p0);
          if (s0[0]) { WL[p0[0]] = a0; WLi[16 + p0[0]] = lane; } if (s0[1]) { WL[p0[1]] = a1; WLi[16 + p0[1]] = lane + 64; }
          const unsigned k1[2] = {fkey(b0), fkey(b1)}; bool s1[2]; int p1[2]; top16<2, false>(k1, s1, p1);
          if (s1[0]) { WL[32 + p1[0]] = b0; WLi[48 + p1[0]] = lane; } if (s1[1]) { WL[32 + p1[1]] = b1; WLi[48 + p1[1]] = lane + 64; } }
        LDS_WAIT(); asm volatile("" ::: "memory");
        float cd[4];
        { const float x0 = WL[lane >> 2]; const f32x4 x1 = *(const LAS f32x4*)(WL + 32 + (lane & 3) * 4);
          cd[0] = x0 + x1[0]; cd[1] = x0 + x1[1]; cd[2] = x0 + x1[2]; cd[3] = x0 + x1[3]; }
        { const unsigned kc[4] = {fkey(cd[0]), fkey(cd[1]), fkey(cd[2]), fkey(cd[3])}; bool sc_[4]; int pc[4]; top16<4, true>(kc, sc_, pc);
          const int ei = WLi[16 + (lane >> 2)] * 128;
#pragma unroll
          for (int jj = 0; jj < 4; ++jj) if (sc_[jj]) { WL[64 + pc[jj]] = cd[jj]; WLi[80 + pc[jj]] = ei + WLi[48 + (lane & 3) * 4 + jj]; } }
        LDS_WAIT(); asm volatile("" ::: "memory");
        const float tv = lane < 16 ? WL[64 + lane] : -INFINITY;
        const float tmax = wave_max(tv);
        const float ev = lane < 16 ? expf(tv - tmax) : 0.f;
        const float gate = ev / wave_sum(ev);
        if (lane < 16) WL[64 + lane] = gate;
        LDS_WAIT(); asm volatile("" ::: "memory");
        float x[32];
        { const f32x4* xr = (const f32x4*)(X1F + (size_t)m * DM);
#pragma unroll
          for (int k = 0; k < 2; ++k)
#pragma unroll
              for (int q = 0; q < 4; ++q) { const f32x4 a = xr[4 * lane + 256 * k + q];
#pragma unroll
                  for (int e = 0; e < 4; ++e) x[16 * k + 4 * q + e] = a[e]; } }
        f32x2v acc[16];
#pragma unroll
        for (int i = 0; i < 16; ++i) acc[i] = (f32x2v){0.f, 0.f};
        v4u ub[2][2], vb[2][2];
#define G_LOAD(bufi, r_) do { const int e_ = __builtin_amdgcn_readfirstlane(WLi[80 + (r_)]); \
            const v4u* ur_ = (const v4u*)(UB + (size_t)e_ * DM); const v4u* vr_ = (const v4u*)(VB + (size_t)e_ * DM); \
            ub[bufi][0] = ur_[lane]; ub[bufi][1] = ur_[lane + 64]; vb[bufi][0] = vr_[lane]; vb[bufi][1] = vr_[lane + 64]; } while (0)
#define G_COMP(bufi, r_) do { const int e_ = __builtin_amdgcn_readfirstlane(WLi[80 + (r_)]); const float gt_ = WL[64 + (r_)]; \
            f32x2v d2 = {0.f, 0.f}; \
            _Pragma("unroll") for (int k = 0; k < 2; ++k) _Pragma("unroll") for (int q = 0; q < 4; ++q) { const int wd = (int)ub[bufi][k][q]; \
                const f32x2v lo_ = __builtin_amdgcn_cvt_pk_f32_fp8(wd, false), hi_ = __builtin_amdgcn_cvt_pk_f32_fp8(wd, true); \
                d2 += lo_ * (f32x2v){x[16 * k + 4 * q], x[16 * k + 4 * q + 1]}; d2 += hi_ * (f32x2v){x[16 * k + 4 * q + 2], x[16 * k + 4 * q + 3]}; } \
            const float dot_ = wave_sum(d2.x + d2.y) * USC[e_]; \
            const float wg_ = gt_ * gelu_erf(dot_) * VSC[e_]; const f32x2v w2_ = {wg_, wg_}; \
            _Pragma("unroll") for (int k = 0; k < 2; ++k) _Pragma("unroll") for (int q = 0; q < 4; ++q) { const int wd = (int)vb[bufi][k][q]; \
                acc[8 * k + 2 * q] += w2_ * __builtin_amdgcn_cvt_pk_f32_fp8(wd, false); acc[8 * k + 2 * q + 1] += w2_ * __builtin_amdgcn_cvt_pk_f32_fp8(wd, true); } } while (0)
        G_LOAD(0, 0);
#pragma unroll 1
        for (int r = 0; r < 16; r += 2) {
            G_LOAD(1, r + 1);
            G_COMP(0, r);
            if (r + 2 < 16) G_LOAD(0, r + 2);
            G_COMP(1, r + 1);
        }
#undef G_LOAD
#undef G_COMP
        __syncthreads();
#pragma unroll
        for (int k = 0; k < 2; ++k)
#pragma unroll
            for (int q = 0; q < 4; ++q) *(LAS f32x4*)(FACC + wave * DM + 16 * lane + 1024 * k + 4 * q) = (f32x4){acc[8 * k + 2 * q].x, acc[8 * k + 2 * q].y, acc[8 * k + 2 * q + 1].x, acc[8 * k + 2 * q + 1].y};
        __syncthreads();
        f32x4 y = ((const f32x4*)(X1F + (size_t)m * DM))[tid] * DN_ALPHA;
#pragma unroll
        for (int w = 0; w < 8; ++w) y = y + *(const LAS f32x4*)(FACC + w * DM + 4 * tid);
        float s = wave_sum((y[0] + y[1]) + (y[2] + y[3]));
        if (lane == 0) RED[wave] = s;
        __syncthreads();
        float tot = 0.f;
#pragma unroll
        for (int w = 0; w < 8; ++w) tot += RED[w];
        const float mean = tot * (1.f / DM);
        y = y - mean;
        float s2 = wave_sum((y[0] * y[0] + y[1] * y[1]) + (y[2] * y[2] + y[3] * y[3]));
        if (lane == 0) RED[8 + wave] = s2;
        __syncthreads();
        float tot2 = 0.f;
#pragma unroll
        for (int w = 0; w < 8; ++w) tot2 += RED[8 + w];
        const float rstd = 1.f / sqrtf(tot2 * (1.f / DM) + LN_EPS);
        const f32x4 o = y * rstd * ((const f32x4*)gw)[tid] + ((const f32x4*)bw)[tid];
        if (l == 0) { ((f32x4*)(wsp<float>(C, WS_XF1) + (size_t)m * DM))[tid] = o;
            v2u p; p.x = pk2(o[0], o[1]); p.y = pk2(o[2], o[3]); ((v2u*)(wsp<bf16>(C, WS_XB) + (size_t)m * DM))[tid] = p; }
        else { float* dst = m < NTP ? C.out + O_YP + (size_t)m * DM : C.out + O_YS + (size_t)(m - NTP) * DM; ((f32x4*)dst)[tid] = o; }
    }
    __syncthreads();
}

#ifndef PH_MASK
#define PH_MASK 0xFF
#endif
#define IN(k) (lo <= (k) && (k) < hi)
#define EN(s) ((PH_MASK >> (s)) & 1)
#define FRESH(CX) Ctx CX = C; { asm volatile("" : "+s"(CX.ws), "+s"(CX.out)); int t_ = CX.tid; asm volatile("" : "+v"(t_)); CX.tid = t_; CX.lane = t_ & 63; CX.wave = __builtin_amdgcn_readfirstlane(t_ >> 6); CX.ctl = (unsigned*)(CX.ws + WS_CTL); }
#define SEAM(k) do { if (IN(k) && IN((k) + 1)) xcd_barrier(bar); } while (0)
template <int l> DI void run_layer(const Ctx& C, const XcdBarrier& bar, int lo, int hi) {
        const int pb = 1 + 7 * l;
        if (EN(0) && IN(pb + 0)) {
            FRESH(K);
            pg8::Gemm g{wsp<bf16>(K, WS_XB), wsp<bf16>(K, WS_WIN) + (size_t)l * PLD * DM, MP, PLD, DM}; pg8::StaticOrder S; S.init(MP, PLD, K.G, (int)blockIdx.x);
            EpiInProj E{wsp<bf16>(K, WS_PROJ), K.out, l};
            pg8::gemm_phase<EpiInProj, pg8::StaticOrder, true, true>(K.lds, g, S, E);
        }
        SEAM(pb + 0);
        if (EN(1) && IN(pb + 1)) { FRESH(K); phase_b(K, l); }
        SEAM(pb + 1);
        if (EN(2) && IN(pb + 2)) { FRESH(K); phase_c(K, l); }
        SEAM(pb + 2);
        if (EN(3) && IN(pb + 3)) {
            FRESH(K);
            pg8::Gemm g{wsp<bf16>(K, WS_MIX), wsp<bf16>(K, WS_WOUT) + (size_t)l * DM * DM, MP, DM, DM}; pg8::StaticOrder S; S.init(MP, DM, K.G, (int)blockIdx.x);
            pg8::EpiF32 E{wsp<float>(K, WS_HS), DM, nullptr};
            pg8::gemm_phase<pg8::EpiF32, pg8::StaticOrder, true, true>(K.lds, g, S, E);
        }
        SEAM(pb + 3);
        if (EN(4) && IN(pb + 4)) { FRESH(K); phase_e(K, l); }
        SEAM(pb + 4);
        if (EN(5) && IN(pb + 5)) {
            FRESH(K);
            pg8::Gemm g{wsp<bf16>(K, WS_X1B), wsp<bf16>(K, WS_W2) + (size_t)l * DM * DM, MP, DM, DM}; pg8::StaticOrder S; S.init(MP, DM, K.G, (int)blockIdx.x);
            pg8::EpiF32 E{wsp<float>(K, WS_HS), DM, nullptr};
            pg8::gemm_phase<pg8::EpiF32, pg8::StaticOrder, true, true>(K.lds, g, S, E);
        }
        SEAM(pb + 5);
        if (EN(6) && IN(pb + 6)) { FRESH(K); phase_g(K, l); }
        SEAM(pb + 6);
}
typedef ArgsK Args;
__global__ void __launch_bounds__(NTHREADS, 2) fwd_kernel(Args args) {
    extern __shared__ __attribute__((aligned(16))) unsigned char lds[];
    Ctx C;
    C.out = args.out; C.ws = args.ws; C.lds = (LAS unsigned char*)lds; C.ctl = (unsigned*)(args.ws + WS_CTL);
    C.tid = threadIdx.x; C.lane = C.tid & 63; C.wave = __builtin_amdgcn_readfirstlane(C.tid >> 6); C.G = gridDim.x;
    volatile LAS unsigned* MISC = (volatile LAS unsigned*)(C.lds + MISC_OFF);
    for (int u = C.tid; u < (LDS_BYTES - RING_BYTES) / 4; u += NTHREADS) ((LAS unsigned*)(C.lds + RING_BYTES))[u] = 0u;
    __syncthreads();
    XcdBarrier bar; bar.bar = C.ctl + CW_BAR; bar.x = 0; bar.st = nullptr;
    if (args.use_bar) bar = xcd_barrier_post(C.ctl + CW_BAR, MISC + 8);
    const int lo = args.ph_lo, hi = args.ph_hi;
    if (EN(7) && IN(0)) { FRESH(K); p0_prologue(K); }
    SEAM(0);
    run_layer<0>(C, bar, lo, hi);
    run_layer<1>(C, bar, lo, hi);
#undef IN
#undef SEAM
}

#ifndef MK_ONE_LAUNCH
#define MK_ONE_LAUNCH 1
#endif
extern "C" void kernel_launch(void* const* d_in, const int* in_sizes, int n_in, void* d_out, int out_size, void* d_ws, size_t ws_size, hipStream_t stream) {
    static int grid = 0;
    if (grid == 0) {
        if (n_in != 30 || out_size != (int)O_END || ws_size < WS_END) { fprintf(stderr, "kernel_launch: unexpected shapes (n_in %d, out %d, ws %zu < %zu); nothing launched\n", n_in, out_size, ws_size, (size_t)WS_END); grid = -1; return; }
        int dev = 0, cus = 0, per_cu = 0;
        if (hipGetDevice(&dev) != hipSuccess || hipDeviceGetAttribute(&cus, hipDeviceAttributeMultiprocessorCount, dev) != hipSuccess) { grid = -1; return; }
        if (hipFuncSetAttribute((const void*)fwd_kernel, hipFuncAttributeMaxDynamicSharedMemorySize, LDS_BYTES) != hipSuccess) { fprintf(stderr, "kernel_launch: hipFuncSetAttribute failed\n"); grid = -1; return; }
        if (hipOccupancyMaxActiveBlocksPerMultiprocessor(&per_cu, (const void*)fwd_kernel, NTHREADS, LDS_BYTES) != hipSuccess || per_cu < 1) { fprintf(stderr, "kernel_launch: occupancy query says %d blocks per CU\n", per_cu); }
        (void)hipGetLastError();
        grid = cus;
    }
    if (grid < 0) return;
    if (hipMemsetAsync((char*)d_ws + WS_CTL, 0, CTL_ZERO_BYTES, stream) != hipSuccess) return;
    Args a{};
    for (int i = 0; i < 30; ++i) a.in[i] = (const float*)d_in[i];
    a.out = (float*)d_out; a.ws = (unsigned char*)d_ws;
#if MK_ONE_LAUNCH
    a.ph_lo = 0; a.ph_hi = N_PHASES; a.use_bar = 1;
    hipLaunchKernelGGL(fwd_kernel, dim3(grid), dim3(NTHREADS), LDS_BYTES, stream, a);
#else
    for (int p = 0; p < N_PHASES; ++p) { a.ph_lo = p; a.ph_hi = p + 1; a.use_bar = 0; hipLaunchKernelGGL(fwd_kernel, dim3(grid), dim3(NTHREADS), LDS_BYTES, stream, a); }
#endif
}
```

Baseline: 5.597 ms.

## Move RWKV scan onto MFMA, stage NSA K/V tiles in LDS, add probes

The RWKV-7 state scan now uses 16x16x32 bf16 MFMA for the state update and readout, replacing scalar FMAs with shuffle reductions. Phase B is changed to write the kk, r and (-kk*a, km) operands in bf16, with the latter packed in a permuted layout the scan can load directly. NSA prompt attention stages K and V^T tiles through double-buffered padded LDS instead of reading them from global memory per fragment, and switches to __expf. Pointers are laundered as global address space so the compiler emits global loads, and macros are added to repeat phases for timing. The scan state and its operands are now rounded to bf16 inside the recurrence, which risks accuracy drift over 2048 steps.

```diff
diff --git a/kernel.hip b/kernel.hip
--- a/kernel.hip
+++ b/kernel.hip
@@ -289,6 +289,8 @@
 typedef __bf16 bf16x2_t __attribute__((ext_vector_type(2)));
 #define LDS_WAIT() asm volatile("s_waitcnt lgkmcnt(0)" ::: "memory")
 #define DI __device__ __forceinline__
+#define GAS __attribute__((address_space(1)))
+template <class T> DI T* launder_g(T* p) { GAS T* g = (GAS T*)p; asm volatile("" : "+s"(g)); return (T*)g; }
 
 DI unsigned pk2(float lo, float hi) { f32x2_t v = {lo, hi}; bf16x2_t b = __builtin_convertvector(v, bf16x2_t); return __builtin_bit_cast(unsigned, b); }
 DI float bf2f(unsigned short u) { return __builtin_bit_cast(float, (unsigned)u << 16); }
@@ -308,12 +310,13 @@
 DI int crow(int reg, int h) { return (reg & 3) + 8 * (reg >> 2) + 4 * h; }
 
 struct ArgsK { const float* in[30]; float* out; unsigned char* ws; int ph_lo, ph_hi, use_bar, pad; };
-typedef __attribute__((address_space(4))) const ArgsK* kargp_t;
+struct ArgsG { const GAS float* in[30]; GAS float* out; GAS unsigned char* ws; int ph_lo, ph_hi, use_bar, pad; };
+typedef __attribute__((address_space(4))) const ArgsG* kargp_t;
 struct Ctx {
     float* out; unsigned char* ws;
     LAS unsigned char* lds; unsigned* ctl;
     int tid, lane, wave, G;
-    DI const float* inp(int k) const { kargp_t p = (kargp_t)__builtin_amdgcn_kernarg_segment_ptr(); asm volatile("" : "+s"(p)); return p->in[k]; }
+    DI const float* inp(int k) const { kargp_t p = (kargp_t)__builtin_amdgcn_kernarg_segment_ptr(); asm volatile("" : "+s"(p)); return (const float*)p->in[k]; }
 };
 template <class T> DI T* wsp(const Ctx& C, size_t off) { return (T*)(C.ws + off); }
 
@@ -552,7 +555,9 @@
             const float kk = kkr * (1.f / sqrtf(fmaxf(ss, 1e-24f)));
             const float km = k * (1.f + (a - 1.f) * kav);
             const float bon = wave_sum(rr * km * rkv);
-            SC[0 * SS + m * 1024 + c] = kk; SC[1 * SS + m * 1024 + c] = dec; SC[2 * SS + m * 1024 + c] = kk * a; SC[3 * SS + m * 1024 + c] = km; SC[4 * SS + m * 1024 + c] = rr; SC[5 * SS + m * 1024 + c] = v;
+            ((bf16*)(SC + 0 * SS))[m * 1024 + c] = (unsigned short)(pk2(kk, 0.f) & 0xffffu); SC[1 * SS + m * 1024 + c] = dec;
+            ((unsigned*)(SC + 2 * SS))[m * 1024 + (c & ~63) + (c & 15) * 4 + ((c >> 4) & 3)] = pk2(-kk * a, km);
+            ((bf16*)(SC + 4 * SS))[m * 1024 + c] = (unsigned short)(pk2(rr, 0.f) & 0xffffu); SC[5 * SS + m * 1024 + c] = v;
             GG[m * 1024 + c] = gp[s][j];
             if (lane == 0) BON[m * 16 + head] = bon;
         }
@@ -592,53 +597,75 @@
     __syncthreads();
 }
 
+#define MFMA16(a, b, c) __builtin_amdgcn_mfma_f32_16x16x32_bf16((a), (b), (c), 0, 0, 0)
 DI void scan_head(const Ctx& C, int l, int row0, int T, int h, const float* S0, float* Sout) {
     const int tid = C.tid, lane = C.lane, wave = C.wave;
-    LAS float* STG = (LAS float*)C.lds;
-    LAS float* YB = (LAS float*)(C.lds + 6 * 32 * 64 * 4);
-    const float* SC = wsp<float>(C, WS_SC); constexpr size_t SS = SC_STRIDE / 4;
+    LAS f32x4* D4 = (LAS f32x4*)C.lds;
+    LAS v4u* BK4 = (LAS v4u*)(C.lds + 8192);
+    LAS f32x4* V4 = (LAS f32x4*)(C.lds + 16384);
+    LAS v4u* R16 = (LAS v4u*)(C.lds + 24576);
+    LAS v4u* KK16 = (LAS v4u*)(C.lds + 28672);
+    LAS float* YB = (LAS float*)(C.lds + 33280);
+    const unsigned char* SCb = C.ws + WS_SC;
+    const bf16* SCKK = (const bf16*)SCb; const float* SCD = (const float*)(SCb + SC_STRIDE); const unsigned* SCBK = (const unsigned*)(SCb + 2 * SC_STRIDE);
+    const bf16* SCR = (const bf16*)(SCb + 4 * SC_STRIDE); const float* SCV = (const float*)(SCb + 5 * SC_STRIDE);
     const float* GG = wsp<float>(C, WS_GG); const float* BON = wsp<float>(C, WS_BON);
     bf16* MIX = wsp<bf16>(C, WS_MIX);
-    const int r = 8 * wave + (lane >> 3), cg = lane & 7;
-    float S[8];
-    if (S0) { const f32x4 a = *(const f32x4*)(S0 + r * 64 + 8 * cg), b = *(const f32x4*)(S0 + r * 64 + 8 * cg + 4);
-#pragma unroll
-        for (int i = 0; i < 4; ++i) { S[i] = a[i]; S[4 + i] = b[i]; } }
-    else {
-#pragma unroll
-        for (int i = 0; i < 8; ++i) S[i] = 0.f; }
+    const int n = lane & 15, rq = lane >> 4, v0 = 16 * (wave & 3); const bool act = wave < 4;
+    f32x4 acc[4];
+#pragma unroll
+    for (int kt = 0; kt < 4; ++kt) acc[kt] = (act && S0) ? *(const f32x4*)(S0 + (v0 + n) * 64 + 16 * kt + 4 * rq) : (f32x4){0.f, 0.f, 0.f, 0.f};
     const int nch = (T + 31) >> 5;
-    f32x4 pf[6];
-#define SCAN_PREFETCH(cc) do { _Pragma("unroll") for (int k = 0; k < 6; ++k) { const int idx = tid + 512 * k, v6 = idx >> 9, rem = idx & 511, st = rem >> 4, f4 = rem & 15, step = (cc) * 32 + st; \
-        pf[k] = step < T ? *(const f32x4*)(SC + v6 * SS + (size_t)(row0 + step) * 1024 + h * 64 + f4 * 4) : (f32x4){0.f, 0.f, 0.f, 0.f}; } } while (0)
+    f32x4 pD, pV; v4u pBK, pRK, pK2;
+    const v4u z4 = {0u, 0u, 0u, 0u};
+#define SCAN_PREFETCH(cc) do { { const int step = (cc) * 32 + (tid >> 4), f4 = tid & 15; const size_t o = (size_t)(row0 + step) * 1024 + h * 64 + f4 * 4; const bool ok = step < T; \
+            pD = ok ? *(const f32x4*)(SCD + o) : (f32x4){0.f, 0.f, 0.f, 0.f}; pV = ok ? *(const f32x4*)(SCV + o) : (f32x4){0.f, 0.f, 0.f, 0.f}; pBK = ok ? *(const v4u*)(SCBK + o) : z4; } \
+        { const int i2 = tid & 255, step = (cc) * 32 + (i2 >> 3); const size_t o = (size_t)(row0 + step) * 1024 + h * 64 + (i2 & 7) * 8; pRK = step < T ? *(const v4u*)((tid < 256 ? SCR : SCKK) + o) : z4; } \
+        { const int step = (cc) * 32 + 32; const size_t o = (size_t)(row0 + step) * 1024 + h * 64 + (tid & 7) * 8; pK2 = (tid < 8 && step < T) ? *(const v4u*)(SCKK + o) : z4; } } while (0)
     SCAN_PREFETCH(0);
     const float gng = C.inp(18)[l * 1024 + h * 64 + lane], gnb = C.inp(19)[l * 1024 + h * 64 + lane];
+    float sk = 0.f;
+    struct StepOps { f32x4 d[4]; v4u bk; float vt; v2u a[4]; };
+#define SCAN_LD(o, st_) do { _Pragma("unroll") for (int kt = 0; kt < 4; ++kt) (o).d[kt] = D4[(st_) * 16 + 4 * kt + rq]; (o).bk = BK4[(st_) * 16 + n]; (o).vt = ((const LAS float*)V4)[(st_) * 64 + v0 + n]; \
+        const LAS unsigned char* src_ = (n & 3) == 1 ? (const LAS unsigned char*)KK16 + ((st_) + 1) * 128 : (const LAS unsigned char*)R16 + (st_) * 128; \
+        (o).a[0] = *(const LAS v2u*)(src_ + 8 * rq); (o).a[1] = *(const LAS v2u*)(src_ + 32 + 8 * rq); (o).a[2] = *(const LAS v2u*)(src_ + 64 + 8 * rq); (o).a[3] = *(const LAS v2u*)(src_ + 96 + 8 * rq); } while (0)
+#define SCAN_YSK(a0_, a1_, a2_, a3_, yv, skv) do { \
+        v4u h0, h1; h0.x = pk2(acc[0][0], acc[0][1]); h0.y = pk2(acc[0][2], acc[0][3]); h0.z = pk2(acc[1][0], acc[1][1]); h0.w = pk2(acc[1][2], acc[1][3]); \
+        h1.x = pk2(acc[2][0], acc[2][1]); h1.y = pk2(acc[2][2], acc[2][3]); h1.z = pk2(acc[3][0], acc[3][1]); h1.w = pk2(acc[3][2], acc[3][3]); \
+        const v4u f0 = {(a0_).x, (a0_).y, (a1_).x, (a1_).y}, f1 = {(a2_).x, (a2_).y, (a3_).x, (a3_).y}; \
+        f32x4 d2 = MFMA16(__builtin_bit_cast(bf16x8, f0), __builtin_bit_cast(bf16x8, h0), ((f32x4){0.f, 0.f, 0.f, 0.f})); \
+        d2 = MFMA16(__builtin_bit_cast(bf16x8, f1), __builtin_bit_cast(bf16x8, h1), d2); yv = d2[0]; skv = d2[1]; } while (0)
     for (int c = 0; c < nch; ++c) {
         __syncthreads();
-#pragma unroll
-        for (int k = 0; k < 6; ++k) ((LAS f32x4*)STG)[tid + 512 * k] = pf[k];
+        D4[tid] = pD; BK4[tid] = pBK; V4[tid] = pV;
+        if (tid < 256) R16[tid] = pRK; else KK16[tid - 256] = pRK;
+        if (tid < 8) KK16[256 + tid] = pK2;
         __syncthreads();
         if (c + 1 < nch) SCAN_PREFETCH(c + 1);
         const int nst = (T - c * 32) < 32 ? (T - c * 32) : 32;
-        for (int st = 0; st < nst; ++st) {
-            const LAS f32x4* q = (const LAS f32x4*)STG + st * 16 + 2 * cg;
-            const f32x4 k0 = q[0 * 512], k1 = q[0 * 512 + 1], d0 = q[1 * 512], d1 = q[1 * 512 + 1], b0 = q[2 * 512], b1 = q[2 * 512 + 1], m0 = q[3 * 512], m1 = q[3 * 512 + 1], r0 = q[4 * 512], r1 = q[4 * 512 + 1];
-            const float vv = STG[(5 * 32 + st) * 64 + r];
-            float sk = S[0] * k0[0];
-#pragma unroll
-            for (int i = 1; i < 4; ++i) sk += S[i] * k0[i];
-#pragma unroll
-            for (int i = 0; i < 4; ++i) sk += S[4 + i] * k1[i];
-            sk += __shfl_xor(sk, 1); sk += __shfl_xor(sk, 2); sk += __shfl_xor(sk, 4);
-#pragma unroll
-            for (int i = 0; i < 4; ++i) { S[i] = S[i] * d0[i] + (vv * m0[i] - sk * b0[i]); S[4 + i] = S[4 + i] * d1[i] + (vv * m1[i] - sk * b1[i]); }
-            float y = S[0] * r0[0];
-#pragma unroll
-            for (int i = 1; i < 4; ++i) y += S[i] * r0[i];
-#pragma unroll
-            for (int i = 0; i < 4; ++i) y += S[4 + i] * r1[i];
-            y += __shfl_xor(y, 1); y += __shfl_xor(y, 2); y += __shfl_xor(y, 4);
-            if (cg == 0) YB[st * 64 + r] = y;
+        float gq[4], bq[4];
+#pragma unroll
+        for (int qq = 0; qq < 4; ++qq) { const int st = wave * 4 + qq; const size_t m = (size_t)row0 + c * 32 + (st < nst ? st : 0);
+            gq[qq] = GG[m * 1024 + h * 64 + lane]; bq[qq] = BON[m * 16 + h]; }
+        if (act) {
+            if (c == 0) {
+                const LAS unsigned char* s0 = (const LAS unsigned char*)KK16;
+                const v2u k0 = *(const LAS v2u*)(s0 + 8 * rq), k1 = *(const LAS v2u*)(s0 + 32 + 8 * rq), k2 = *(const LAS v2u*)(s0 + 64 + 8 * rq), k3 = *(const LAS v2u*)(s0 + 96 + 8 * rq);
+                float yd; SCAN_YSK(k0, k1, k2, k3, sk, yd); (void)yd;
+            }
+            StepOps cur; SCAN_LD(cur, 0);
+#pragma unroll 2
+            for (int st = 0; st < nst; ++st) {
+                StepOps nx; { const int sn = st + 1 < 32 ? st + 1 : 31; SCAN_LD(nx, sn); }
+#pragma unroll
+                for (int kt = 0; kt < 4; ++kt) acc[kt] = acc[kt] * cur.d[kt];
+                v4u b2 = z4; b2.x = rq == 0 ? pk2(sk, cur.vt) : 0u;
+#pragma unroll
+                for (int kt = 0; kt < 4; ++kt) { v4u a2 = z4; a2.x = rq == 0 ? cur.bk[kt] : 0u; acc[kt] = MFMA16(__builtin_bit_cast(bf16x8, a2), __builtin_bit_cast(bf16x8, b2), acc[kt]); }
+                float y; SCAN_YSK(cur.a[0], cur.a[1], cur.a[2], cur.a[3], y, sk);
+                if (rq == 0) YB[st * 64 + v0 + n] = y;
+                cur = nx;
+            }
         }
         __syncthreads();
 #pragma unroll
@@ -651,16 +678,18 @@
                 const float dv = y - mean;
                 const float var = wave_sum(dv * dv) * (1.f / 64.f);
                 const float yn = dv * (1.f / sqrtf(var + GN_EPS)) * gng + gnb;
-                const float o = (yn + BON[m * 16 + h] * STG[(5 * 32 + st) * 64 + lane]) * GG[m * 1024 + h * 64 + lane];
+                const float o = (yn + bq[qq] * ((const LAS float*)V4)[st * 64 + lane]) * gq[qq];
                 MIX[m * DM + h * 64 + lane] = (unsigned short)(pk2(o, 0.f) & 0xffffu);
             }
         }
     }
 #undef SCAN_PREFETCH
-    { f32x4 a, b;
-#pragma unroll
-        for (int i = 0; i < 4; ++i) { a[i] = S[i]; b[i] = S[4 + i]; }
-        *(f32x4*)(Sout + r * 64 + 8 * cg) = a; *(f32x4*)(Sout + r * 64 + 8 * cg + 4) = b; }
+#undef SCAN_LD
+#undef SCAN_YSK
+    if (act) {
+#pragma unroll
+        for (int kt = 0; kt < 4; ++kt) *(f32x4*)(Sout + (v0 + n) * 64 + 16 * kt + 4 * rq) = acc[kt];
+    }
 }
 
 #define MFMA32(a, b, c) __builtin_amdgcn_mfma_f32_32x32x16_bf16((a), (b), (c), 0, 0, 0)
@@ -672,21 +701,38 @@
     const v2u a = *(const v2u*)p, b = *(const v2u*)(p + 8);
     v4u o; o.x = a.x; o.y = a.y; o.z = b.x; o.w = b.y; return __builtin_bit_cast(bf16x8, o);
 }
-#define ATT_TILE(KROW_PTR, VT_PTR0, VT_PTR1, VALID_EXPR) do { \
+constexpr int KT_STRIDE = 144, VTT_STRIDE = 136, KT_BYTES = 64 * KT_STRIDE, TILE_BYTES = KT_BYTES + 64 * VTT_STRIDE, TILE_OFF = 74752;
+struct TileRegs { v4u k, v; };
+DI TileRegs tile_load(const bf16* kbase, size_t kstride, const bf16* vbase, size_t vstride, int tid) {
+    TileRegs r; const int row = tid >> 3, ch = tid & 7;
+    r.k = *(const v4u*)(kbase + (size_t)row * kstride + ch * 8); r.v = *(const v4u*)(vbase + (size_t)row * vstride + ch * 8); return r;
+}
+DI void tile_store(LAS unsigned char* buf, const TileRegs& r, int tid) {
+    const int row = tid >> 3, ch = tid & 7;
+    *(LAS v4u*)(buf + row * KT_STRIDE + ch * 16) = r.k;
+    *(LAS v2u*)(buf + KT_BYTES + row * VTT_STRIDE + ch * 16) = (v2u){r.v.x, r.v.y}; *(LAS v2u*)(buf + KT_BYTES + row * VTT_STRIDE + ch * 16 + 8) = (v2u){r.v.z, r.v.w};
+}
+DI bf16x8 ld_vt_lds(const LAS unsigned char* p) {
+    const v2u a = *(const LAS v2u*)p, b = *(const LAS v2u*)(p + 16);
+    v4u o; o.x = a.x; o.y = a.y; o.z = b.x; o.w = b.y; return __builtin_bit_cast(bf16x8, o);
+}
+#define ATT_BLOCK(BUF, KEYBLK0, VALID_EXPR) do { \
+    _Pragma("unroll") for (int tile = 0; tile < 2; ++tile) { const int key0 = (KEYBLK0) + tile * 32; \
         f32x16 a_ = zero16; \
-        _Pragma("unroll") for (int s = 0; s < 4; ++s) { const bf16x8 kf = *(const bf16x8*)((KROW_PTR) + 16 * s + 8 * hi); a_ = MFMA32(kf, qf[s], a_); } \
+        _Pragma("unroll") for (int s = 0; s < 4; ++s) { const bf16x8 kf = *(const LAS bf16x8*)((BUF) + (tile * 32 + q) * KT_STRIDE + 32 * s + 16 * hi); a_ = MFMA32(kf, qf[s], a_); } \
         float tm = NEG_BIG; \
         _Pragma("unroll") for (int i = 0; i < 16; ++i) { const int key = key0 + crow(i, hi); const bool ok = (VALID_EXPR); a_[i] = ok ? a_[i] * 0.125f : NEG_BIG; tm = fmaxf(tm, a_[i]); } \
         tm = fmaxf(tm, __shfl_xor(tm, 32)); \
-        const float mn = fmaxf(mrun, tm); const float sc_ = expf(mrun - mn); \
+        const float mn = fmaxf(mrun, tm); const float sc_ = __expf(mrun - mn); \
         float ps = 0.f; \
-        _Pragma("unroll") for (int i = 0; i < 16; ++i) { const float p_ = a_[i] > -1e29f ? expf(a_[i] - mn) : 0.f; a_[i] = p_; ps += p_; } \
+        _Pragma("unroll") for (int i = 0; i < 16; ++i) { const float p_ = a_[i] > -1e29f ? __expf(a_[i] - mn) : 0.f; a_[i] = p_; ps += p_; } \
         ps += __shfl_xor(ps, 32); \
         lrun = lrun * sc_ + ps; mrun = mn; \
         _Pragma("unroll") for (int i = 0; i < 16; ++i) { oa[0][i] *= sc_; oa[1][i] *= sc_; } \
         _Pragma("unroll") for (int s = 0; s < 2; ++s) { const bf16x8 pb = pack8(a_, s); \
-            oa[0] = MFMA32(ld_vt((VT_PTR0) + 16 * s + 4 * hi), pb, oa[0]); oa[1] = MFMA32(ld_vt((VT_PTR1) + 16 * s + 4 * hi), pb, oa[1]); } \
-    } while (0)
+            oa[0] = MFMA32(ld_vt_lds((BUF) + KT_BYTES + q * VTT_STRIDE + (tile * 32 + 16 * s + 4 * hi) * 2), pb, oa[0]); \
+            oa[1] = MFMA32(ld_vt_lds((BUF) + KT_BYTES + (32 + q) * VTT_STRIDE + (tile * 32 + 16 * s + 4 * hi) * 2), pb, oa[1]); } \
+    } } while (0)
 
 DI void nsa_prompt_unit(const Ctx& C, int l, int b, int kvh, int qt) {
     const int tid = C.tid, lane = C.lane, wave = C.wave;
@@ -694,6 +740,7 @@
     LAS float* IMP = (LAS float*)C.lds;
     LAS float* IMPV = (LAS float*)(C.lds + 65536);
     LAS unsigned* SELM = (LAS unsigned*)(C.lds + 65536 + 8192);
+    LAS unsigned char* TB = C.lds + TILE_OFF;
     const bf16* P = wsp<bf16>(C, WS_PROJ);
     const int tok = qt * 64 + th * 32 + q;
     const size_t m = (size_t)b * 2048 + tok;
@@ -706,10 +753,11 @@
     for (int s = 0; s < 4; ++s) qf[s] = *(const bf16x8*)(P + m * PLD + Q_OFF + head * 64 + 16 * s + 8 * hi);
     f32x16 out0 = zero16, out1 = zero16;
     const float g0 = sigmoidf_(bf2f(P[m * PLD + GL_OFF + head * 3 + 0])), g1 = sigmoidf_(bf2f(P[m * PLD + GL_OFF + head * 3 + 1])), g2 = sigmoidf_(bf2f(P[m * PLD + GL_OFF + head * 3 + 2]));
+    TileRegs tr = tile_load(wsp<bf16>(C, WS_KCB) + (size_t)bk * 4096, 64, wsp<bf16>(C, WS_VCBT) + (size_t)bk * 4096, 64, tid);
+    __syncthreads();
+    tile_store(TB, tr, tid);
     __syncthreads();
     {
-        const bf16* KCB = wsp<bf16>(C, WS_KCB) + (size_t)bk * 4096;
-        const bf16* VCBT = wsp<bf16>(C, WS_VCBT) + (size_t)bk * 4096;
         f32x16 sc[2];
         const int nvalid = (tok + 1) >> 5;
         float mx = NEG_BIG;
@@ -717,7 +765,7 @@
         for (int tile = 0; tile < 2; ++tile) {
             f32x16 a_ = zero16;
 #pragma unroll
-            for (int s = 0; s < 4; ++s) { const bf16x8 kf = *(const bf16x8*)(KCB + (size_t)(tile * 32 + q) * 64 + 16 * s + 8 * hi); a_ = MFMA32(kf, qf[s], a_); }
+            for (int s = 0; s < 4; ++s) { const bf16x8 kf = *(const LAS bf16x8*)(TB + (tile * 32 + q) * KT_STRIDE + 32 * s + 16 * hi); a_ = MFMA32(kf, qf[s], a_); }
 #pragma unroll
             for (int i = 0; i < 16; ++i) { const int n = tile * 32 + crow(i, hi); a_[i] = n < nvalid ? a_[i] * 0.125f : NEG_BIG; mx = fmaxf(mx, a_[i]); }
             sc[tile] = a_;
@@ -727,7 +775,7 @@
 #pragma unroll
         for (int tile = 0; tile < 2; ++tile)
 #pragma unroll
-            for (int i = 0; i < 16; ++i) { const float p_ = sc[tile][i] > -1e29f ? expf(sc[tile][i] - mx) : 0.f; sc[tile][i] = p_; sum += p_; }
+            for (int i = 0; i < 16; ++i) { const float p_ = sc[tile][i] > -1e29f ? __expf(sc[tile][i] - mx) : 0.f; sc[tile][i] = p_; sum += p_; }
         sum += __shfl_xor(sum, 32);
         const float inv = nvalid > 0 ? 1.f / sum : 0.f;
         f32x16 oc0 = zero16, oc1 = zero16;
@@ -740,8 +788,8 @@
                 *(LAS f32x4*)(IMP + ((size_t)(g * 64 + th * 32 + q)) * 64 + tile * 32 + 8 * i4 + 4 * hi) = v; }
 #pragma unroll
             for (int s = 0; s < 2; ++s) { const bf16x8 pb = pack8(sc[tile], s);
-                oc0 = MFMA32(ld_vt(VCBT + (size_t)q * 64 + tile * 32 + 16 * s + 4 * hi), pb, oc0);
-                oc1 = MFMA32(ld_vt(VCBT + (size_t)(32 + q) * 64 + tile * 32 + 16 * s + 4 * hi), pb, oc1); }
+                oc0 = MFMA32(ld_vt_lds(TB + KT_BYTES + q * VTT_STRIDE + (tile * 32 + 16 * s + 4 * hi) * 2), pb, oc0);
+                oc1 = MFMA32(ld_vt_lds(TB + KT_BYTES + (32 + q) * VTT_STRIDE + (tile * 32 + 16 * s + 4 * hi) * 2), pb, oc1); }
         }
 #pragma unroll
         for (int i = 0; i < 16; ++i) { out0[i] = g0 * oc0[i]; out1[i] = g0 * oc1[i]; }
@@ -775,31 +823,46 @@
         __syncthreads();
     }
     const unsigned selm = SELM[th * 32 + q];
+    unsigned uni;
+    { unsigned u0 = SELM[lane];
+#pragma unroll
+      for (int o = 1; o < 64; o <<= 1) u0 |= __shfl_xor(u0, o);
+      uni = __builtin_amdgcn_readfirstlane(u0); }
     {
+        const bf16* KB = P + (size_t)b * 2048 * PLD + KS_OFF + kvh * 64;
         const bf16* VT = wsp<bf16>(C, WS_VTS) + (size_t)bk * 64 * 2048;
         f32x16 oa[2] = {zero16, zero16}; float mrun = NEG_BIG, lrun = 0.f;
-        for (int j = 0; j <= qt; ++j) {
+        unsigned rem = uni; int j = __builtin_ctz(rem); rem &= rem - 1;
+        tr = tile_load(KB + (size_t)(j * 64) * PLD, PLD, VT + j * 64, 2048, tid);
+        for (int k = 0;; ++k) {
+            LAS unsigned char* buf = TB + (k & 1) * TILE_BYTES;
+            tile_store(buf, tr, tid);
+            __syncthreads();
+            const int jn = rem ? __builtin_ctz(rem) : -1; rem &= rem - 1;
+            if (jn >= 0) tr = tile_load(KB + (size_t)(jn * 64) * PLD, PLD, VT + jn * 64, 2048, tid);
             const bool mine = (selm >> j) & 1u;
-            if (!__any(mine)) continue;
-#pragma unroll
-            for (int tile = 0; tile < 2; ++tile) {
-                const int key0 = j * 64 + tile * 32;
-                ATT_TILE(P + ((size_t)b * 2048 + key0 + q) * PLD + KS_OFF + kvh * 64, VT + (size_t)q * 2048 + key0, VT + (size_t)(32 + q) * 2048 + key0, (mine && key <= tok));
-            }
+            if (__any(mine)) ATT_BLOCK(buf, j * 64, (mine && key <= tok));
+            if (jn < 0) break;
+            j = jn;
         }
         const float il = g1 / lrun;
 #pragma unroll
         for (int i = 0; i < 16; ++i) { out0[i] += il * oa[0][i]; out1[i] += il * oa[1][i]; }
     }
     {
+        const bf16* KB = P + (size_t)b * 2048 * PLD + KW_OFF + kvh * 64;
         const bf16* VT = wsp<bf16>(C, WS_VTW) + (size_t)bk * 64 * 2048;
         f32x16 oa[2] = {zero16, zero16}; float mrun = NEG_BIG, lrun = 0.f;
-        for (int j = (qt > 8 ? qt - 8 : 0); j <= qt; ++j) {
-#pragma unroll
-            for (int tile = 0; tile < 2; ++tile) {
-                const int key0 = j * 64 + tile * 32;
-                ATT_TILE(P + ((size_t)b * 2048 + key0 + q) * PLD + KW_OFF + kvh * 64, VT + (size_t)q * 2048 + key0, VT + (size_t)(32 + q) * 2048 + key0, (key <= tok && key + 511 >= tok));
-            }
+        int j = qt > 8 ? qt - 8 : 0;
+        tr = tile_load(KB + (size_t)(j * 64) * PLD, PLD, VT + j * 64, 2048, tid);
+        __syncthreads();
+        for (int k = 0;; ++k, ++j) {
+            LAS unsigned char* buf = TB + (k & 1) * TILE_BYTES;
+            tile_store(buf, tr, tid);
+            __syncthreads();
+            if (j < qt) tr = tile_load(KB + (size_t)((j + 1) * 64) * PLD, PLD, VT + (j + 1) * 64, 2048, tid);
+            ATT_BLOCK(buf, j * 64, (key <= tok && key + 511 >= tok));
+            if (j >= qt) break;
         }
         const float il = g2 / lrun;
 #pragma unroll
@@ -939,33 +1002,28 @@
 #define C_MASK 7
 #endif
 constexpr int PC_SCAN_P = 64, PC_ATT_P = 512, PC_ATT_S = 128, PC_SCAN_S = 128, PC_ITEMS = PC_SCAN_P + PC_ATT_P + PC_ATT_S + PC_SCAN_S;
-DI void phase_c(const Ctx& C0, int l) {
+DI void phase_c(const Ctx& C0, int lq, int cmask = 7) {
+    const int l = lq & 1;
     LAS int* slot = (LAS int*)(C0.lds + MISC_OFF + 64);
     for (;;) {
         __syncthreads();
-        if (C0.tid == 0) *slot = (int)atomicAdd(C0.ctl + CW_QUEUE + 64 * l, 1u);
+        if (C0.tid == 0) *slot = (int)atomicAdd(C0.ctl + CW_QUEUE + 64 * lq, 1u);
         __syncthreads();
         int it = *slot;
         if (it >= PC_ITEMS) break;
-        Ctx K = C0; { asm volatile("" : "+s"(K.ws), "+s"(K.out)); int t_ = K.tid; asm volatile("" : "+v"(t_)); K.tid = t_; K.lane = t_ & 63; K.wave = __builtin_amdgcn_readfirstlane(t_ >> 6); }
+        Ctx K = C0; { K.ws = launder_g(K.ws); K.out = launder_g(K.out); int t_ = K.tid; asm volatile("" : "+v"(t_)); K.tid = t_; K.lane = t_ & 63; K.wave = __builtin_amdgcn_readfirstlane(t_ >> 6); }
         const Ctx& C = K;
         if (it < PC_SCAN_P || it >= PC_SCAN_P + PC_ATT_P + PC_ATT_S) {
             int row0, T, h; const float* S0; float* So;
             if (it < PC_SCAN_P) { const int b = it >> 4; h = it & 15; row0 = b * 2048; T = 2048; S0 = nullptr; So = C.out + O_RW_P + ((size_t)(l * 4 + b) * 16 + h) * 4096; }
             else { const int u = it - (PC_SCAN_P + PC_ATT_P + PC_ATT_S), b = u >> 4; h = u & 15; row0 = NTP + b * 4; T = 4; S0 = C.inp(6) + ((size_t)(l * 8 + b) * 16 + h) * 4096; So = C.out + O_RW_S + ((size_t)(l * 8 + b) * 16 + h) * 4096; }
-#if (C_MASK & 1)
-            scan_head(C, l, row0, T, h, S0, So);
-#endif
+            if (cmask & 1) scan_head(C, l, row0, T, h, S0, So);
         } else if (it < PC_SCAN_P + PC_ATT_P) {
             const int u = it - PC_SCAN_P, qt = 31 - (u >> 4), bk = u & 15;
-#if (C_MASK & 2)
-            nsa_prompt_unit(C, l, bk >> 2, bk & 3, qt);
-#endif
+            if (cmask & 2) nsa_prompt_unit(C, l, bk >> 2, bk & 3, qt);
         } else {
             const int u = it - (PC_SCAN_P + PC_ATT_P);
-#if (C_MASK & 4)
-            nsa_sample_item(C, l, u >> 4, (u >> 2) & 3, u & 3);
-#endif
+            if (cmask & 4) nsa_sample_item(C, l, u >> 4, (u >> 2) & 3, u & 3);
         }
     }
     __syncthreads();
@@ -1137,38 +1195,49 @@
 #endif
 #define IN(k) (lo <= (k) && (k) < hi)
 #define EN(s) ((PH_MASK >> (s)) & 1)
-#define FRESH(CX) Ctx CX = C; { asm volatile("" : "+s"(CX.ws), "+s"(CX.out)); int t_ = CX.tid; asm volatile("" : "+v"(t_)); CX.tid = t_; CX.lane = t_ & 63; CX.wave = __builtin_amdgcn_readfirstlane(t_ >> 6); CX.ctl = (unsigned*)(CX.ws + WS_CTL); }
+#define FRESH(CX) Ctx CX = C; { CX.ws = launder_g(CX.ws); CX.out = launder_g(CX.out); int t_ = CX.tid; asm volatile("" : "+v"(t_)); CX.tid = t_; CX.lane = t_ & 63; CX.wave = __builtin_amdgcn_readfirstlane(t_ >> 6); CX.ctl = (unsigned*)(CX.ws + WS_CTL); }
+#ifndef PROBE_REP
+#define PROBE_REP 0
+#endif
+#ifndef PROBE_CMASK
+#define PROBE_CMASK 7
+#endif
+#define NREP(s) (((PROBE_REP >> (s)) & 1) ? 2 : 1)
+#define REPBAR(s, rep) do { if (NREP(s) == 2 && (rep) == 0 && (hi - lo) > 1) xcd_barrier(bar); } while (0)
 #define SEAM(k) do { if (IN(k) && IN((k) + 1)) xcd_barrier(bar); } while (0)
 template <int l> DI void run_layer(const Ctx& C, const XcdBarrier& bar, int lo, int hi) {
         const int pb = 1 + 7 * l;
-        if (EN(0) && IN(pb + 0)) {
+        _Pragma("unroll") for (int rep = 0; rep < NREP(0); ++rep) if (EN(0) && IN(pb + 0)) {
             FRESH(K);
             pg8::Gemm g{wsp<bf16>(K, WS_XB), wsp<bf16>(K, WS_WIN) + (size_t)l * PLD * DM, MP, PLD, DM}; pg8::StaticOrder S; S.init(MP, PLD, K.G, (int)blockIdx.x);
             EpiInProj E{wsp<bf16>(K, WS_PROJ), K.out, l};
             pg8::gemm_phase<EpiInProj, pg8::StaticOrder, true, true>(K.lds, g, S, E);
+            REPBAR(0, rep);
         }
         SEAM(pb + 0);
-        if (EN(1) && IN(pb + 1)) { FRESH(K); phase_b(K, l); }
+        _Pragma("unroll") for (int rep = 0; rep < NREP(1); ++rep) if (EN(1) && IN(pb + 1)) { FRESH(K); phase_b(K, l); REPBAR(1, rep); }
         SEAM(pb + 1);
-        if (EN(2) && IN(pb + 2)) { FRESH(K); phase_c(K, l); }
+        _Pragma("unroll") for (int rep = 0; rep < NREP(2); ++rep) if (EN(2) && IN(pb + 2)) { FRESH(K); phase_c(K, l + 2 * rep, rep == 0 ? PROBE_CMASK : 7); REPBAR(2, rep); }
         SEAM(pb + 2);
-        if (EN(3) && IN(pb + 3)) {
+        _Pragma("unroll") for (int rep = 0; rep < NREP(3); ++rep) if (EN(3) && IN(pb + 3)) {
             FRESH(K);
             pg8::Gemm g{wsp<bf16>(K, WS_MIX), wsp<bf16>(K, WS_WOUT) + (size_t)l * DM * DM, MP, DM, DM}; pg8::StaticOrder S; S.init(MP, DM, K.G, (int)blockIdx.x);
             pg8::EpiF32 E{wsp<float>(K, WS_HS), DM, nullptr};
             pg8::gemm_phase<pg8::EpiF32, pg8::StaticOrder, true, true>(K.lds, g, S, E);
+            REPBAR(3, rep);
         }
         SEAM(pb + 3);
-        if (EN(4) && IN(pb + 4)) { FRESH(K); phase_e(K, l); }
+        _Pragma("unroll") for (int rep = 0; rep < NREP(4); ++rep) if (EN(4) && IN(pb + 4)) { FRESH(K); phase_e(K, l); REPBAR(4, rep); }
         SEAM(pb + 4);
-        if (EN(5) && IN(pb + 5)) {
+        _Pragma("unroll") for (int rep = 0; rep < NREP(5); ++rep) if (EN(5) && IN(pb + 5)) {
             FRESH(K);
             pg8::Gemm g{wsp<bf16>(K, WS_X1B), wsp<bf16>(K, WS_W2) + (size_t)l * DM * DM, MP, DM, DM}; pg8::StaticOrder S; S.init(MP, DM, K.G, (int)blockIdx.x);
             pg8::EpiF32 E{wsp<float>(K, WS_HS), DM, nullptr};
             pg8::gemm_phase<pg8::EpiF32, pg8::StaticOrder, true, true>(K.lds, g, S, E);
+            REPBAR(5, rep);
         }
         SEAM(pb + 5);
-        if (EN(6) && IN(pb + 6)) { FRESH(K); phase_g(K, l); }
+        _Pragma("unroll") for (int rep = 0; rep < NREP(6); ++rep) if (EN(6) && IN(pb + 6)) { FRESH(K); phase_g(K, l); REPBAR(6, rep); }
         SEAM(pb + 6);
 }
 typedef ArgsK Args;
@@ -1183,7 +1252,7 @@
     XcdBarrier bar; bar.bar = C.ctl + CW_BAR; bar.x = 0; bar.st = nullptr;
     if (args.use_bar) bar = xcd_barrier_post(C.ctl + CW_BAR, MISC + 8);
     const int lo = args.ph_lo, hi = args.ph_hi;
-    if (EN(7) && IN(0)) { FRESH(K); p0_prologue(K); }
+    _Pragma("unroll") for (int rep = 0; rep < NREP(7); ++rep) if (EN(7) && IN(0)) { FRESH(K); p0_prologue(K); REPBAR(7, rep); }
     SEAM(0);
     run_layer<0>(C, bar, lo, hi);
     run_layer<1>(C, bar, lo, hi);
```

Result: faster. 4.629 ms (-17.3%).
